# Kernel tuning notes

Measured on AMD Instinct MI355X. Metric: run time of the kernel, lower is better.

Reference implementation:

```python
"""Two-layer hybrid decoder trunk (causal).

Layer 0 (even): one combined input projection feeds two parallel head groups,
  A = HGRN2 gated linear recurrence with state expansion (chunkwise form),
  B = MoBA block-sparse softmax attention (gathers the top-3 past key blocks plus
      the query's own block), partial rotary on the first quarter of head dims;
  outputs are concatenated, multiplied by a SiLU gate path of the same width,
  and mapped back by one output projection.
Layer 1 (odd): the same scheme with head groups
  C = causal depthwise conv (width 4) + Griffin RG-LRU (associative scan),
  D = RetNet multi-scale retention (chunkwise-recurrent form).
Every layer: x += mixer(RMSNorm(x)); x += CrossAttn(RMSNorm(x), RMSNorm(mem)).
Final RMSNorm.

Inputs : x (BATCH, SEQ, D_MODEL) f32, mem (BATCH, 256, D_MODEL) f32,
         positions (BATCH, SEQ) int32, plus parameters (see setup_inputs).
Output : (BATCH, SEQ, D_MODEL).
"""
import jax
import jax.numpy as jnp
from jax import lax
import numpy as np

D_MODEL = 1024
BATCH = 8
SEQ = 2048
DEPTH = 2

MEM_LEN = 256
HEAD_DIM = 128
A_HEADS = 8
B_HEADS = 8
A_WIDTH = A_HEADS * HEAD_DIM
B_WIDTH = B_HEADS * HEAD_DIM
EVEN_WIDTH = A_WIDTH + B_WIDTH
EVEN_IN = 3 * A_WIDTH + 3 * B_WIDTH + EVEN_WIDTH
C_WIDTH = D_MODEL
C_BLOCKS = 8
C_BLOCK_DIM = C_WIDTH // C_BLOCKS
CONV_WIDTH = 4
RG_C = 8.0
D_HEADS = 8
D_WIDTH = D_HEADS * HEAD_DIM
ODD_WIDTH = C_WIDTH + D_WIDTH
ODD_IN = C_WIDTH + 3 * D_WIDTH + ODD_WIDTH
HGRN_CHUNK = 32
RET_CHUNK = 64
MOBA_BLOCK = 256
MOBA_TOPK = 3
MOBA_QCHUNK = 16
ROPE_THETA = 500000.0
ROPE_DIM = HEAD_DIM // 4
RET_THETA = 10000.0
XA_HEADS = 4
XA_HEAD_DIM = 128
XA_WIDTH = XA_HEADS * XA_HEAD_DIM
N_EVEN = (DEPTH + 1) // 2
N_ODD = DEPTH // 2
EPS = 1e-6


def rms_norm(x, gain):
    xf = x.astype(jnp.float32)
    y = xf * lax.rsqrt(jnp.mean(xf * xf, axis=-1, keepdims=True) + EPS)
    return (y * gain.astype(jnp.float32)).astype(x.dtype)


def head_rms_norm(o, gain):
    H, d = o.shape[-2:]
    y = o * lax.rsqrt(jnp.mean(o * o, axis=-1, keepdims=True) + EPS)
    return y * gain.astype(jnp.float32).reshape(H, d)


def head_group_norm(o, gain, bias):
    H, d = o.shape[-2:]
    mu = jnp.mean(o, axis=-1, keepdims=True)
    var = jnp.mean(jnp.square(o - mu), axis=-1, keepdims=True)
    y = (o - mu) * lax.rsqrt(var + EPS)
    return y * gain.astype(jnp.float32).reshape(H, d) + bias.astype(jnp.float32).reshape(H, d)


def rotary(x, pos, rot_dim, theta):
    half = rot_dim // 2
    inv = theta ** (-jnp.arange(half, dtype=jnp.float32) / half)
    ang = pos.astype(jnp.float32)[..., None] * inv
    cos = jnp.cos(ang)[:, :, None, :]
    sin = jnp.sin(ang)[:, :, None, :]
    xf = x.astype(jnp.float32)
    x1, x2, rest = xf[..., :half], xf[..., half:rot_dim], xf[..., rot_dim:]
    out = jnp.concatenate([x1 * cos - x2 * sin, x2 * cos + x1 * sin, rest], axis=-1)
    return out.astype(x.dtype)


def chunk_state_scan(decay, u):
    def step(s, inp):
        dec, uc = inp
        return dec * s + uc, s
    s0 = jnp.zeros(u.shape[:2] + u.shape[3:], u.dtype)
    _, s_prev = lax.scan(step, s0, (jnp.moveaxis(decay, 2, 0), jnp.moveaxis(u, 2, 0)))
    return jnp.moveaxis(s_prev, 0, 2)


def hgrn2_chunked(q, f_logit, i, lb):
    B, S, H, d = q.shape
    n = S // HGRN_CHUNK
    def to_chunks(t):
        return t.astype(jnp.float32).reshape(B, n, HGRN_CHUNK, H, d).transpose(0, 3, 1, 2, 4)
    lbb = lb.astype(jnp.float32)[None, :, None, None, :]
    f = lbb + (1.0 - lbb) * jax.nn.sigmoid(to_chunks(f_logit))
    k = 1.0 - f
    qc, vc = to_chunks(q), to_chunks(i)
    b = jnp.cumsum(jnp.log(f), axis=3)
    b_last = b[:, :, :, -1:, :]
    q_dec = qc * jnp.exp(b)
    k_inv = k * jnp.exp(-b)
    k_end = k * jnp.exp(b_last - b)
    causal = jnp.tril(jnp.ones((HGRN_CHUNK, HGRN_CHUNK), bool))
    att = jnp.where(causal, jnp.einsum('bhncd,bhnsd->bhncs', q_dec, k_inv), 0.0)
    o_intra = jnp.einsum('bhncs,bhnsv->bhncv', att, vc)
    u = jnp.einsum('bhnsd,bhnsv->bhndv', k_end, vc)
    decay = jnp.exp(b_last[:, :, :, 0, :])[..., None]
    s_prev = chunk_state_scan(decay, u)
    o_inter = jnp.einsum('bhncd,bhndv->bhncv', q_dec, s_prev)
    return (o_intra + o_inter).transpose(0, 2, 3, 1, 4).reshape(B, S, H, d)


def moba_attention(q, k, v):
    B, S, H, d = q.shape
    nb = -(-S // MOBA_BLOCK)
    s_pad = nb * MOBA_BLOCK
    n_sel = min(MOBA_TOPK, nb - 1)
    n_chunks = s_pad // MOBA_QCHUNK
    scale = d ** -0.5
    def to_bhsd(t):
        t = t.astype(jnp.float32).transpose(0, 2, 1, 3)
        return jnp.pad(t, ((0, 0), (0, 0), (0, s_pad - S), (0, 0)))
    q, k, v = to_bhsd(q), to_bhsd(k), to_bhsd(v)
    k_blocks = k.reshape(B, H, nb, MOBA_BLOCK, d)
    v_blocks = v.reshape(B, H, nb, MOBA_BLOCK, d)
    if n_sel > 0:
        k_mean = jnp.mean(k_blocks, axis=3)
        gate = jnp.einsum('bhsd,bhnd->bhsn', q, k_mean)
        q_block = jnp.arange(s_pad) // MOBA_BLOCK
        fully_past = jnp.arange(nb)[None, :] < q_block[:, None]
        gate = jnp.where(fully_past, gate, -jnp.inf)
        top_val, top_idx = lax.top_k(gate, n_sel)
        sel_valid = jnp.isfinite(top_val)
    else:
        top_idx = jnp.zeros((B, H, s_pad, 0), jnp.int32)
        sel_valid = jnp.zeros((B, H, s_pad, 0), bool)
    def per_chunk(t):
        return jnp.moveaxis(t.reshape(B, H, n_chunks, MOBA_QCHUNK, *t.shape[3:]), 2, 0)
    b_ix = jnp.arange(B)[:, None, None, None]
    h_ix = jnp.arange(H)[None, :, None, None]
    n_gather = n_sel * MOBA_BLOCK
    def attend(args):
        c, qc, idx, valid = args
        start = c * MOBA_QCHUNK
        own = start // MOBA_BLOCK
        k_own = lax.dynamic_slice_in_dim(k, own * MOBA_BLOCK, MOBA_BLOCK, axis=2)
        v_own = lax.dynamic_slice_in_dim(v, own * MOBA_BLOCK, MOBA_BLOCK, axis=2)
        q_pos = start + jnp.arange(MOBA_QCHUNK)
        k_pos = own * MOBA_BLOCK + jnp.arange(MOBA_BLOCK)
        s_own = jnp.einsum('bhqd,bhjd->bhqj', qc, k_own) * scale
        s_own = jnp.where(k_pos[None, :] <= q_pos[:, None], s_own, -jnp.inf)
        k_sel = k_blocks[b_ix, h_ix, idx]
        v_sel = v_blocks[b_ix, h_ix, idx]
        s_sel = jnp.einsum('bhqd,bhqnjd->bhqnj', qc, k_sel) * scale
        s_sel = jnp.where(valid[..., None], s_sel, -jnp.inf)
        p = jax.nn.softmax(jnp.concatenate([s_sel.reshape(B, H, MOBA_QCHUNK, n_gather), s_own], axis=-1), axis=-1)
        p_sel = p[..., :n_gather].reshape(B, H, MOBA_QCHUNK, n_sel, MOBA_BLOCK)
        p_own = p[..., n_gather:]
        return jnp.einsum('bhqnj,bhqnjd->bhqd', p_sel, v_sel) + jnp.einsum('bhqj,bhjd->bhqd', p_own, v_own)
    out = lax.map(attend, (jnp.arange(n_chunks), per_chunk(q), per_chunk(top_idx), per_chunk(sel_valid)))
    out = jnp.moveaxis(out, 0, 2).reshape(B, H, s_pad, d)[:, :, :S]
    return out.transpose(0, 2, 1, 3)


def rglru_branch(cx, conv_w, conv_b, wa, ba, wx, bx, lam):
    B, S, C = cx.shape
    xc = lax.conv_general_dilated(cx, conv_w[:, None, :], window_strides=(1,),
                                  padding=[(CONV_WIDTH - 1, 0)],
                                  dimension_numbers=('NWC', 'WIO', 'NWC'),
                                  feature_group_count=C)
    xf = xc.astype(jnp.float32) + conv_b.astype(jnp.float32)
    xb = xf.reshape(B, S, C_BLOCKS, C_BLOCK_DIM)
    r = jax.nn.sigmoid(jnp.einsum('bshi,hij->bshj', xb, wa.astype(jnp.float32)).reshape(B, S, C) + ba.astype(jnp.float32))
    ig = jax.nn.sigmoid(jnp.einsum('bshi,hij->bshj', xb, wx.astype(jnp.float32)).reshape(B, S, C) + bx.astype(jnp.float32))
    log_a = -RG_C * r * jax.nn.softplus(-lam.astype(jnp.float32))
    a = jnp.exp(log_a)
    u = jnp.sqrt(-jnp.expm1(2.0 * log_a)) * ig * xf
    def combine(left, right):
        a1, b1 = left
        a2, b2 = right
        return a1 * a2, a2 * b1 + b2
    _, h = lax.associative_scan(combine, (a, u), axis=1)
    return h


def retention_chunked(q, k, v, pos):
    B, S, H, d = q.shape
    n = S // RET_CHUNK
    q = rotary(q, pos, d, RET_THETA)
    k = rotary(k, pos, d, RET_THETA)
    def to_chunks(t):
        return t.astype(jnp.float32).reshape(B, n, RET_CHUNK, H, d).transpose(0, 3, 1, 2, 4)
    qc, kc, vc = to_chunks(q), to_chunks(k) * (d ** -0.5), to_chunks(v)
    log_g = jnp.log(1.0 - 2.0 ** (-5.0 - jnp.arange(H, dtype=jnp.float32)))
    idx = jnp.arange(RET_CHUNK, dtype=jnp.float32)
    diff = idx[:, None] - idx[None, :]
    dmask = jnp.where(diff >= 0, jnp.exp(jnp.maximum(diff, 0.0) * log_g[:, None, None]), 0.0)
    att = jnp.einsum('bhncd,bhnsd->bhncs', qc, kc) * dmask[None, :, None]
    o_intra = jnp.einsum('bhncs,bhnsv->bhncv', att, vc)
    q_dec = qc * jnp.exp((idx + 1.0)[None, :] * log_g[:, None])[None, :, None, :, None]
    k_end = kc * jnp.exp((RET_CHUNK - 1.0 - idx)[None, :] * log_g[:, None])[None, :, None, :, None]
    u = jnp.einsum('bhnsd,bhnsv->bhndv', k_end, vc)
    chunk_decay = jnp.broadcast_to(jnp.exp(RET_CHUNK * log_g)[None, :, None, None, None], (1, H, n, 1, 1))
    s_prev = chunk_state_scan(chunk_decay, u)
    o_inter = jnp.einsum('bhncd,bhndv->bhncv', q_dec, s_prev)
    return (o_intra + o_inter).transpose(0, 2, 3, 1, 4).reshape(B, S, H, d)


def even_mixer(xn, pos, lb, w_in, hgrn_gain, w_out):
    B, S, _ = xn.shape
    h = jnp.einsum('bsd,de->bse', xn, w_in)
    splits = np.cumsum([A_WIDTH] * 3 + [B_WIDTH] * 3).tolist()
    aq, af, ai, bq, bk, bv, z = jnp.split(h, splits, axis=-1)
    def heads(t):
        return t.reshape(B, S, -1, HEAD_DIM)
    oa = hgrn2_chunked(heads(aq), heads(af), heads(ai), lb.reshape(A_HEADS, HEAD_DIM))
    oa = head_rms_norm(oa, hgrn_gain)
    ob = moba_attention(rotary(heads(bq), pos, ROPE_DIM, ROPE_THETA),
                        rotary(heads(bk), pos, ROPE_DIM, ROPE_THETA), heads(bv))
    y = jnp.concatenate([oa.reshape(B, S, A_WIDTH), ob.reshape(B, S, B_WIDTH)], axis=-1).astype(xn.dtype)
    y = y * jax.nn.silu(z)
    return jnp.einsum('bse,ed->bsd', y, w_out)


def odd_mixer(xn, pos, w_in, conv_w, conv_b, wa, ba, wx, bx, lam, ret_gain, ret_bias, w_out):
    B, S, _ = xn.shape
    h = jnp.einsum('bsd,de->bse', xn, w_in)
    splits = np.cumsum([C_WIDTH] + [D_WIDTH] * 3).tolist()
    cx, dq, dk, dv, z = jnp.split(h, splits, axis=-1)
    oc = rglru_branch(cx, conv_w, conv_b, wa, ba, wx, bx, lam)
    def heads(t):
        return t.reshape(B, S, D_HEADS, HEAD_DIM)
    od = head_group_norm(retention_chunked(heads(dq), heads(dk), heads(dv), pos), ret_gain, ret_bias)
    y = jnp.concatenate([oc, od.reshape(B, S, D_WIDTH)], axis=-1).astype(xn.dtype)
    y = y * jax.nn.silu(z)
    return jnp.einsum('bse,ed->bsd', y, w_out)


def memory_cross_attention(xn, mem, mem_gain, wq, wkv, wo):
    B, S, _ = xn.shape
    M = mem.shape[1]
    mn = rms_norm(mem, mem_gain)
    q = jnp.einsum('bsd,de->bse', xn, wq).reshape(B, S, XA_HEADS, XA_HEAD_DIM)
    kv = jnp.einsum('bmd,de->bme', mn, wkv)
    k, v = jnp.split(kv, 2, axis=-1)
    k = k.reshape(B, M, XA_HEADS, XA_HEAD_DIM)
    v = v.reshape(B, M, XA_HEADS, XA_HEAD_DIM)
    s = jnp.einsum('bqhd,bkhd->bhqk', q.astype(jnp.float32), k.astype(jnp.float32)) * (XA_HEAD_DIM ** -0.5)
    p = jax.nn.softmax(s, axis=-1)
    o = jnp.einsum('bhqk,bkhd->bqhd', p, v.astype(jnp.float32)).reshape(B, S, XA_WIDTH).astype(xn.dtype)
    return jnp.einsum('bse,ed->bsd', o, wo)


def setup_inputs(seed: int = 0) -> dict:
    key = jax.random.key(seed)
    ks = jax.random.split(key, 26)
    def w(k, shape, fan_in, scale=1.0):
        return jax.random.normal(k, shape, jnp.float32) * (scale * fan_in ** -0.5)
    def gain(k, shape):
        return 1.0 + 0.02 * jax.random.normal(k, shape, jnp.float32)
    def small(k, shape):
        return 0.02 * jax.random.normal(k, shape, jnp.float32)
    x = jax.random.normal(ks[0], (BATCH, SEQ, D_MODEL), jnp.float32)
    mem = jax.random.normal(ks[1], (BATCH, MEM_LEN, D_MODEL), jnp.float32)
    offsets = jax.random.randint(ks[2], (BATCH, 1), 0, 4096, dtype=jnp.int32)
    positions = (jnp.arange(SEQ, dtype=jnp.int32)[None, :] + offsets).astype(jnp.int32)
    u = jax.random.uniform(ks[16], (N_ODD, C_WIDTH), jnp.float32, minval=0.9, maxval=0.999)
    a0 = u ** (1.0 / RG_C)
    lam = jnp.log(a0) - jnp.log1p(-a0)
    return {
        'x': x,
        'mem': mem,
        'positions': positions,
        'hgrn_lb_logits': 0.5 * jax.random.normal(ks[3], (DEPTH + 1, A_WIDTH), jnp.float32),
        'ev_norm': gain(ks[4], (N_EVEN, D_MODEL)),
        'ev_w_in': w(ks[5], (N_EVEN, D_MODEL, EVEN_IN), D_MODEL),
        'ev_hgrn_gain': gain(ks[6], (N_EVEN, A_WIDTH)),
        'ev_w_out': w(ks[7], (N_EVEN, EVEN_WIDTH, D_MODEL), EVEN_WIDTH),
        'od_norm': gain(ks[8], (N_ODD, D_MODEL)),
        'od_w_in': w(ks[9], (N_ODD, D_MODEL, ODD_IN), D_MODEL),
        'od_conv_w': w(ks[10], (N_ODD, CONV_WIDTH, C_WIDTH), CONV_WIDTH),
        'od_conv_b': small(ks[11], (N_ODD, C_WIDTH)),
        'od_rg_wa': w(ks[12], (N_ODD, C_BLOCKS, C_BLOCK_DIM, C_BLOCK_DIM), C_BLOCK_DIM),
        'od_rg_ba': small(ks[13], (N_ODD, C_WIDTH)),
        'od_rg_wx': w(ks[14], (N_ODD, C_BLOCKS, C_BLOCK_DIM, C_BLOCK_DIM), C_BLOCK_DIM),
        'od_rg_bx': small(ks[15], (N_ODD, C_WIDTH)),
        'od_rg_lambda': lam,
        'od_ret_gain': gain(ks[17], (N_ODD, D_WIDTH)),
        'od_ret_bias': small(ks[18], (N_ODD, D_WIDTH)),
        'od_w_out': w(ks[19], (N_ODD, ODD_WIDTH, D_MODEL), ODD_WIDTH),
        'xa_norm': gain(ks[20], (DEPTH, D_MODEL)),
        'xa_mem_norm': gain(ks[21], (DEPTH, D_MODEL)),
        'xa_wq': w(ks[22], (DEPTH, D_MODEL, XA_WIDTH), D_MODEL),
        'xa_wkv': w(ks[23], (DEPTH, D_MODEL, 2 * XA_WIDTH), D_MODEL),
        'xa_wo': w(ks[24], (DEPTH, XA_WIDTH, D_MODEL), XA_WIDTH),
        'final_norm': gain(ks[25], (D_MODEL,)),
    }


def reference(x, mem, positions, hgrn_lb_logits, ev_norm, ev_w_in, ev_hgrn_gain, ev_w_out,
              od_norm, od_w_in, od_conv_w, od_conv_b, od_rg_wa, od_rg_ba, od_rg_wx, od_rg_bx,
              od_rg_lambda, od_ret_gain, od_ret_bias, od_w_out,
              xa_norm, xa_mem_norm, xa_wq, xa_wkv, xa_wo, final_norm):
    lb_all = jnp.cumsum(jax.nn.softmax(hgrn_lb_logits.astype(jnp.float32), axis=0), axis=0)
    for layer in range(DEPTH):
        if layer % 2 == 0:
            e = layer // 2
            x = x + even_mixer(rms_norm(x, ev_norm[e]), positions, lb_all[layer],
                               ev_w_in[e], ev_hgrn_gain[e], ev_w_out[e])
        else:
            o = layer // 2
            x = x + odd_mixer(rms_norm(x, od_norm[o]), positions, od_w_in[o], od_conv_w[o], od_conv_b[o],
                              od_rg_wa[o], od_rg_ba[o], od_rg_wx[o], od_rg_bx[o], od_rg_lambda[o],
                              od_ret_gain[o], od_ret_bias[o], od_w_out[o])
        x = x + memory_cross_attention(rms_norm(x, xa_norm[layer]), mem, xa_mem_norm[layer],
                                       xa_wq[layer], xa_wkv[layer], xa_wo[layer])
    return rms_norm(x, final_norm)
```

## Files before the change

kernel.hip:

```cpp
#include <hip/hip_runtime.h>
#include <cstdio>
#include <cstdint>
#include <math.h>

#define LAS __attribute__((address_space(3)))
#define GAS __attribute__((address_space(1)))
typedef unsigned short bf16_t;
typedef short bf16x8 __attribute__((ext_vector_type(8)));
typedef float f32x4 __attribute__((ext_vector_type(4)));
typedef float f32x2 __attribute__((ext_vector_type(2)));
typedef unsigned u32x4 __attribute__((ext_vector_type(4)));
typedef unsigned u32x2 __attribute__((ext_vector_type(2)));
typedef __bf16 bf16x2_t __attribute__((ext_vector_type(2)));

constexpr int DM = 1024, SEQ = 2048, NB = 8, MEML = 256, HD = 128, MROWS = NB * SEQ;
constexpr float EPS = 1e-6f;
constexpr float QK_SCALE = 0.08838834764831845f;
constexpr float LOG2E = 1.4426950408889634f;

constexpr size_t MiB = 1u << 20;
constexpr size_t WS_CTL = 0, CTL_ZERO_BYTES = 1 * MiB;
constexpr size_t WS_WEIN = 1 * MiB;
constexpr size_t WS_WOIN = 17 * MiB;
constexpr size_t WS_WEOUT = 29 * MiB;
constexpr size_t WS_WOOUT = 33 * MiB;
constexpr size_t WS_WXQ = 37 * MiB;
constexpr size_t WS_WXKV = 39 * MiB;
constexpr size_t WS_WXO = 43 * MiB;
constexpr size_t WS_WRG = 45 * MiB;
constexpr size_t WS_XAKV = 46 * MiB;
constexpr size_t WS_MISC = 54 * MiB;
constexpr size_t WS_MN = 55 * MiB;
constexpr size_t WS_XB = 63 * MiB;
constexpr size_t WS_H0 = 95 * MiB, WS_H1 = 127 * MiB, WS_H2 = 159 * MiB, WS_Y = 191 * MiB;
constexpr size_t WS_ST = 223 * MiB;
constexpr size_t WS_END = 255 * MiB;
constexpr size_t HSTRIDE = 32 * MiB / 2;
constexpr int CW_BAR = 4096;
constexpr size_t CTL_KMS = 512 * 1024;
constexpr size_t CTL_SSQ = 256 * 1024;

constexpr int RING_BYTES = 131072, MISC_OFF = RING_BYTES + 320, PTR_OFF = RING_BYTES + 512  , GD_OFF = RING_BYTES + 1024  , LDS_BYTES = 147456;
constexpr int NWAVES = 8, NTHR = 512;

#define __hip_atomic_fetch_add_(p, v) (void)__hip_atomic_fetch_add((p), (v), __ATOMIC_RELAXED, __HIP_MEMORY_SCOPE_AGENT)
#define RLX_AGENT __ATOMIC_RELAXED, __HIP_MEMORY_SCOPE_AGENT
#define LDS_WAIT() asm volatile("s_waitcnt lgkmcnt(0)" ::: "memory")
__device__ __forceinline__ unsigned pk2(float lo, float hi) { f32x2 v = {lo, hi}; bf16x2_t b = __builtin_convertvector(v, bf16x2_t); return __builtin_bit_cast(unsigned, b); }
__device__ __forceinline__ float bf2f(bf16_t v) { return __uint_as_float(((unsigned)v) << 16); }
__device__ __forceinline__ bf16_t f2bf(float f) { return (bf16_t)(pk2(f, 0.f) & 0xffffu); }
typedef unsigned long long u64;
__device__ __forceinline__ unsigned uni32(unsigned v) { return (unsigned)__builtin_amdgcn_readfirstlane((int)v); }
__device__ __forceinline__ u64 uni64(u64 v) { return ((u64)uni32((unsigned)(v >> 32)) << 32) | uni32((unsigned)v); }
__device__ __forceinline__ float unif(float v) { return __uint_as_float(uni32(__float_as_uint(v))); }
__device__ __forceinline__ void lds_barrier() { asm volatile("s_waitcnt lgkmcnt(0)" ::: "memory"); __builtin_amdgcn_s_barrier(); asm volatile("" ::: "memory"); }
__device__ __forceinline__ float wave_sum(float v) {
#pragma unroll
    for (int o = 1; o < 64; o <<= 1) v += __shfl_xor(v, o);
    return v;
}
__device__ __forceinline__ float wave_max(float v) {
#pragma unroll
    for (int o = 1; o < 64; o <<= 1) v = fmaxf(v, __shfl_xor(v, o));
    return v;
}
__device__ __forceinline__ float sigmoidf_(float x) { return __builtin_amdgcn_rcpf(1.f + __expf(-x)); }
__device__ __forceinline__ float siluf_(float x) { return x * __builtin_amdgcn_rcpf(1.f + __expf(-x)); }

namespace pg8 {
constexpr int BM = 256, BK = 64, HALF = 128, HTB = HALF * BK * 2, STAGE_BYTES = 8 * HTB, NXCD = 8, WGM = 8;
__device__ __forceinline__ int lds_byte(int r, int c) { const int st = (r >> 4) * 2 + (c >> 5), rr = r & 15, cc = c & 31, ob = rr * 64 + cc * 2; return st * 1024 + (ob ^ (((ob >> 9) & 1) << 5)); }
__device__ __forceinline__ void stage_rc(int b, int& R, int& C) { const int st = b / 1024, sb = b % 1024, swz = sb ^ (((sb >> 9) & 1) << 5); R = (st >> 1) * 16 + swz / 64; C = (st & 1) * 32 + (swz % 64) / 2; }
__device__ __forceinline__ int perm32(int rho) { const int n = rho >> 4, i = rho & 15; return 8 * (i >> 2) + 4 * n + (i & 3); }

struct Unit { int g, pm, pn; };
struct GD {
    const GAS bf16_t* A; const GAS bf16_t* Bt; int nM, nN;
    int kind;
    GAS bf16_t* O; int ldc; int split_cols; long split_stride; int silu_t;
    const GAS float* ssq_r; float scale;
    const GAS float* base; GAS float* out; GAS bf16_t* xb; GAS float* ssq_w; int nunits; int diag; const GAS float* rope; GAS float* kms; int zshift; int pad2_;
};
struct Sched {
    int G, c;
    __device__ __forceinline__ bool next(int i, Unit& u, const LAS GD* gd) const {
        const int n0 = (int)uni32((unsigned)gd[0].nunits), n1 = (int)uni32((unsigned)gd[1].nunits);
        if ((int)uni32((unsigned)gd[0].zshift) < 0) {
            long Lp = (long)(i >> 1) * G + c; if (Lp >= (long)n0) return false;
            u.g = i & 1; int wgid = (int)Lp; const int nM = (int)uni32((unsigned)gd[0].nM), nN = (int)uni32((unsigned)gd[0].nN);
            { const int q = n0 / NXCD, r = n0 % NXCD, xcd = wgid % NXCD, off = wgid / NXCD; wgid = (xcd < r ? xcd * (q + 1) : r * (q + 1) + (xcd - r) * q) + off; }
            const int nig = WGM * nN, gid = wgid / nig, fm = gid * WGM, gsz = (nM - fm) < WGM ? (nM - fm) : WGM;
            u.pm = fm + ((wgid % nig) % gsz); u.pn = (wgid % nig) / gsz; return true;
        }
        long L = (long)i * G + c; if (L >= (long)(n0 + n1)) return false;
        const int g = (L >= n0) ? 1 : 0; u.g = g;
        int wgid = (int)L - (g ? n0 : 0); const int nwg = g ? n1 : n0, nM = (int)uni32((unsigned)gd[g].nM), nN = (int)uni32((unsigned)gd[g].nN);
        { const int q = nwg / NXCD, r = nwg % NXCD, xcd = wgid % NXCD, off = wgid / NXCD; wgid = (xcd < r ? xcd * (q + 1) : r * (q + 1) + (xcd - r) * q) + off; }
        if (g && (int)uni32((unsigned)gd[1].diag)) { const int l = wgid >> 5, r = wgid & 31; u.pm = l * 8 + (r & 7); u.pn = l * 4 + (r >> 3); return true; }
        const int nig = WGM * nN, gid = wgid / nig, fm = gid * WGM, gsz = (nM - fm) < WGM ? (nM - fm) : WGM;
        u.pm = fm + ((wgid % nig) % gsz); u.pn = (wgid % nig) / gsz; return true;
    }
};

template <bool BASE16  , bool WOUT  >
__device__ __forceinline__ void epilogue(const f32x4 (&acc)[2][2][4][2], const LAS GD* dl, const Unit& u, int wr, int wc, int fr, int fq) {
    GD d;
    d.kind = (int)uni32((unsigned)dl->kind);
    if (d.kind == 0) { d.O = (GAS bf16_t*)uni64((u64)dl->O); d.ldc = (int)uni32((unsigned)dl->ldc); d.split_cols = (int)uni32((unsigned)dl->split_cols); d.split_stride = (long)uni64((u64)dl->split_stride);
        d.silu_t = (int)uni32((unsigned)dl->silu_t); d.ssq_r = (const GAS float*)uni64((u64)dl->ssq_r); d.scale = unif(dl->scale); d.rope = (const GAS float*)uni64((u64)dl->rope); d.kms = (GAS float*)uni64((u64)dl->kms); d.zshift = (int)uni32((unsigned)dl->zshift); }
    else { d.base = (const GAS float*)uni64((u64)dl->base); d.out = (GAS float*)uni64((u64)dl->out); d.xb = (GAS bf16_t*)uni64((u64)dl->xb); d.ssq_w = (GAS float*)uni64((u64)dl->ssq_w); }
    const int row0 = u.pm * BM + wr * 64 + fr;
    if (d.kind == 0) {
        int colt = u.pn * BM; GAS bf16_t* base = d.O; bool act = false; int tsp = -1;
        if (d.split_cols) { const int t = colt / d.split_cols; base += (size_t)t * d.split_stride; colt -= t * d.split_cols; act = (t == d.silu_t); tsp = t; if (act) base += (size_t)d.zshift * d.split_stride; }
        const int col0 = colt + wc * 32 + 8 * fq;
        const bool do_rope = (d.rope != nullptr) && (tsp == 0 || tsp == 1) && (wc == 0);
        const bool do_km = (d.rope != nullptr) && (tsp == 1);
        float cs_[2][2][4];
#pragma unroll
        for (int bj = 0; bj < 2; ++bj)
#pragma unroll
            for (int n = 0; n < 2; ++n)
#pragma unroll
                for (int e = 0; e < 4; ++e) cs_[bj][n][e] = 0.f;
        float rsv[8];
        { const GAS float* sq_ = d.ssq_r ? d.ssq_r : (const GAS float*)d.O;
#pragma unroll
          for (int it = 0; it < 8; ++it) rsv[it] = sq_[row0 + (it >> 2) * HALF + (it & 3) * 16];
          const bool hs_ = d.ssq_r != nullptr;
#pragma unroll
          for (int it = 0; it < 8; ++it) { const float r_ = d.scale * rsqrtf(fabsf(rsv[it]) * (1.f / 1024.f) + EPS); rsv[it] = hs_ ? r_ : d.scale; } }
#define EPI0_ROWS(ROPE_) do { \
        f32x4 tcn[4]; \
        if (ROPE_) { const GAS f32x4* tp = (const GAS f32x4*)(d.rope + (size_t)row0 * 32 + 16 * (fq & 1)); \
_Pragma("unroll") \
            for (int q4 = 0; q4 < 4; ++q4) tcn[q4] = tp[q4]; } \
_Pragma("unroll") \
        for (int ai = 0; ai < 2; ++ai) \
_Pragma("unroll") \
            for (int m = 0; m < 4; ++m) { \
                const int row = row0 + ai * HALF + m * 16; \
                const float rs = rsv[ai * 4 + m]; \
                GAS bf16_t* rowp = base + (size_t)row * d.ldc + col0; \
                f32x4 tc[4]; \
                if (ROPE_) { \
_Pragma("unroll") \
                    for (int q4 = 0; q4 < 4; ++q4) tc[q4] = tcn[q4]; \
                    if (ai * 4 + m < 7) { const int rown = row0 + ((ai * 4 + m + 1) >> 2) * HALF + ((ai * 4 + m + 1) & 3) * 16; const GAS f32x4* tp = (const GAS f32x4*)(d.rope + (size_t)rown * 32 + 16 * (fq & 1)); \
_Pragma("unroll") \
                        for (int q4 = 0; q4 < 4; ++q4) tcn[q4] = tp[q4]; } } \
_Pragma("unroll") \
                for (int bj = 0; bj < 2; ++bj) { \
                    f32x4 v0 = acc[ai][bj][m][0] * rs, v1 = acc[ai][bj][m][1] * rs; \
                    if (act) { \
_Pragma("unroll") \
                        for (int e = 0; e < 4; ++e) { v0[e] = siluf_(v0[e]); v1[e] = siluf_(v1[e]); } \
                    } \
                    if (ROPE_) { \
                        const float sg = (fq < 2) ? -1.f : 1.f; \
_Pragma("unroll") \
                        for (int e = 0; e < 4; ++e) { \
                            const float p0 = __shfl_xor(v0[e], 32), p1 = __shfl_xor(v1[e], 32); \
                            const float c0 = tc[e >> 1][2 * (e & 1)], s0 = tc[e >> 1][2 * (e & 1) + 1], c1 = tc[2 + (e >> 1)][2 * (e & 1)], s1 = tc[2 + (e >> 1)][2 * (e & 1) + 1]; \
                            v0[e] = v0[e] * c0 + sg * p0 * s0; v1[e] = v1[e] * c1 + sg * p1 * s1; \
                        } \
                    } \
                    if (do_km) { \
_Pragma("unroll") \
                        for (int e = 0; e < 4; ++e) { cs_[bj][0][e] += v0[e]; cs_[bj][1][e] += v1[e]; } \
                    } \
                    u32x4 w; w.x = pk2(v0[0], v0[1]); w.y = pk2(v0[2], v0[3]); w.z = pk2(v1[0], v1[1]); w.w = pk2(v1[2], v1[3]); \
                    *(GAS u32x4*)(rowp + bj * HALF) = w; \
                } \
            } \
        } while (0)
        if (do_rope) EPI0_ROWS(true); else EPI0_ROWS(false);
#undef EPI0_ROWS
        if (do_km) {
            GAS float* kp = d.kms + (size_t)u.pm * DM + colt + wc * 32 + 8 * fq;
#pragma unroll
            for (int bj = 0; bj < 2; ++bj)
#pragma unroll
                for (int n = 0; n < 2; ++n)
#pragma unroll
                    for (int e = 0; e < 4; ++e) { float v = cs_[bj][n][e]; v += __shfl_xor(v, 1); v += __shfl_xor(v, 2); v += __shfl_xor(v, 4); v += __shfl_xor(v, 8);
                        if (fr == 0) __hip_atomic_fetch_add_(kp + bj * HALF + 4 * n + e, v); }
        }
    } else {
        const int col0 = u.pn * BM + wc * 32 + 8 * fq;
        f32x4 bq[3][2][2] = {};
#define EPI_BLOAD(set_, it_) do { const size_t offn_ = (size_t)(row0 + ((it_) >> 2) * HALF + ((it_) & 3) * 16) * DM + col0; \
            _Pragma("unroll") for (int bj = 0; bj < 2; ++bj) { \
                if (BASE16) { const u32x4 w_ = *(const GAS u32x4*)((const GAS bf16_t*)d.base + offn_ + bj * HALF); bq[set_][bj][0] = __builtin_bit_cast(f32x4, w_); } \
                else { bq[set_][bj][0] = *(const GAS f32x4*)(d.base + offn_ + bj * HALF); bq[set_][bj][1] = *(const GAS f32x4*)(d.base + offn_ + bj * HALF + 4); } } } while (0)
        EPI_BLOAD(0, 0); EPI_BLOAD(1, 1);
#pragma unroll
        for (int ai = 0; ai < 2; ++ai)
#pragma unroll
            for (int m = 0; m < 4; ++m) {
                const int row = row0 + ai * HALF + m * 16;
                const size_t off = (size_t)row * DM + col0;
                float s = 0.f;
                f32x4 bc[2][2];
#pragma unroll
                for (int bj = 0; bj < 2; ++bj) { bc[bj][0] = bq[(ai * 4 + m) % 3][bj][0]; bc[bj][1] = bq[(ai * 4 + m) % 3][bj][1]; }
                if (ai * 4 + m < 6) EPI_BLOAD((ai * 4 + m + 2) % 3, ai * 4 + m + 2);
#pragma unroll
                for (int bj = 0; bj < 2; ++bj) {
                    f32x4 b0 = bc[bj][0], b1 = bc[bj][1];
                    if (BASE16) { const u32x4 w_ = __builtin_bit_cast(u32x4, bc[bj][0]);
                        b0 = (f32x4){__uint_as_float(w_.x << 16), __uint_as_float(w_.x & 0xffff0000u), __uint_as_float(w_.y << 16), __uint_as_float(w_.y & 0xffff0000u)};
                        b1 = (f32x4){__uint_as_float(w_.z << 16), __uint_as_float(w_.z & 0xffff0000u), __uint_as_float(w_.w << 16), __uint_as_float(w_.w & 0xffff0000u)}; }
                    const f32x4 v0 = acc[ai][bj][m][0] + b0, v1 = acc[ai][bj][m][1] + b1;
                    if (WOUT) { *(GAS f32x4*)(d.out + off + bj * HALF) = v0; *(GAS f32x4*)(d.out + off + bj * HALF + 4) = v1; }
                    if (d.kind == 2) {
                        u32x4 w; w.x = pk2(v0[0], v0[1]); w.y = pk2(v0[2], v0[3]); w.z = pk2(v1[0], v1[1]); w.w = pk2(v1[2], v1[3]);
                        *(GAS u32x4*)(d.xb + off + bj * HALF) = w;
                        s += (v0[0] * v0[0] + v0[1] * v0[1]) + (v0[2] * v0[2] + v0[3] * v0[3]) + (v1[0] * v1[0] + v1[1] * v1[1]) + (v1[2] * v1[2] + v1[3] * v1[3]);
                    }
                }
                if (d.kind == 2) {
                    s += __shfl_xor(s, 16); s += __shfl_xor(s, 32);
                    if (fq == 0) __hip_atomic_fetch_add_(d.ssq_w + row, s);
                }
                asm volatile("" ::: "memory");
            }
#undef EPI_BLOAD
    }
}

__device__ __forceinline__ void epilogue_fin(f32x4 (&acc)[2][2][4][2], const LAS GD* dl, const Unit& u, int wr, int wc, int fr, int fq) {
    GD d;
    d.base = (const GAS float*)uni64((u64)dl->base); d.out = (GAS float*)uni64((u64)dl->out); d.ssq_w = (GAS float*)uni64((u64)dl->ssq_w);
    d.ssq_r = (const GAS float*)uni64((u64)dl->ssq_r); d.kms = (GAS float*)uni64((u64)dl->kms);
    const int row0 = u.pm * BM + wr * 64 + fr;
    {
        const unsigned col0 = (unsigned)(u.pn * BM + wc * 32 + 8 * fq), off0 = (unsigned)row0 * DM + col0;
        u32x4 bn[2];
#pragma unroll
        for (int bj = 0; bj < 2; ++bj) bn[bj] = *(const GAS u32x4*)((const GAS bf16_t*)d.base + (off0 + bj * HALF));
#pragma unroll
        for (int ai = 0; ai < 2; ++ai)
#pragma unroll
            for (int m = 0; m < 4; ++m) {
                float s_ = 0.f;
                u32x4 bc[2];
#pragma unroll
                for (int bj = 0; bj < 2; ++bj) bc[bj] = bn[bj];
                if (ai * 4 + m < 7) { const unsigned offn = off0 + (unsigned)(((ai * 4 + m + 1) >> 2) * HALF + ((ai * 4 + m + 1) & 3) * 16) * DM;
#pragma unroll
                    for (int bj = 0; bj < 2; ++bj) bn[bj] = *(const GAS u32x4*)((const GAS bf16_t*)d.base + (offn + bj * HALF)); }
#pragma unroll
                for (int bj = 0; bj < 2; ++bj) {
                    const u32x4 w_ = bc[bj];
                    const f32x4 b0 = (f32x4){__uint_as_float(w_.x << 16), __uint_as_float(w_.x & 0xffff0000u), __uint_as_float(w_.y << 16), __uint_as_float(w_.y & 0xffff0000u)};
                    const f32x4 b1 = (f32x4){__uint_as_float(w_.z << 16), __uint_as_float(w_.z & 0xffff0000u), __uint_as_float(w_.w << 16), __uint_as_float(w_.w & 0xffff0000u)};
                    f32x4 v0 = acc[ai][bj][m][0] + b0, v1 = acc[ai][bj][m][1] + b1;
                    asm volatile("" : "+v"(v0), "+v"(v1));
                    s_ += (v0[0] * v0[0] + v0[1] * v0[1]) + (v0[2] * v0[2] + v0[3] * v0[3]) + (v1[0] * v1[0] + v1[1] * v1[1]) + (v1[2] * v1[2] + v1[3] * v1[3]);
                    acc[ai][bj][m][0] = v0; acc[ai][bj][m][1] = v1;
                }
                s_ += __shfl_xor(s_, 16); s_ += __shfl_xor(s_, 32);
                if (fq == 0) __hip_atomic_fetch_add_(d.ssq_w + (unsigned)(row0 + ai * HALF + m * 16), s_);
                asm volatile("" ::: "memory");
            }
        asm volatile("s_waitcnt vmcnt(0)" ::: "memory");
        __syncthreads();
        if (wr == 0 && wc == 0 && fr == 0 && fq == 0) {
            GAS unsigned* cnt = (GAS unsigned*)d.kms + 16 * u.pm;
            __builtin_amdgcn_fence(__ATOMIC_RELEASE, "agent"); asm volatile("s_waitcnt vmcnt(0)" ::: "memory");
            (void)__hip_atomic_fetch_add(cnt, 1u, __ATOMIC_RELAXED, __HIP_MEMORY_SCOPE_AGENT);
            unsigned sp_ = 0u; while (__hip_atomic_load(cnt, __ATOMIC_RELAXED, __HIP_MEMORY_SCOPE_AGENT) < 4u && ++sp_ < (1u << 22)) __builtin_amdgcn_s_sleep(1);
            __builtin_amdgcn_fence(__ATOMIC_ACQUIRE, "agent"); asm volatile("s_waitcnt vmcnt(0)" ::: "memory");
        }
        __syncthreads();
        f32x4 gm[2][2]; float rsv[8];
#pragma unroll
        for (int bj = 0; bj < 2; ++bj) { gm[bj][0] = *(const GAS f32x4*)(d.ssq_r + (col0 + bj * HALF)); gm[bj][1] = *(const GAS f32x4*)(d.ssq_r + (col0 + bj * HALF + 4)); }
#pragma unroll
        for (int it = 0; it < 8; ++it) rsv[it] = __hip_atomic_load(d.ssq_w + (unsigned)(row0 + (it >> 2) * HALF + (it & 3) * 16), __ATOMIC_RELAXED, __HIP_MEMORY_SCOPE_AGENT);
#pragma unroll
        for (int it = 0; it < 8; ++it) rsv[it] = rsqrtf(rsv[it] * (1.f / 1024.f) + EPS);
#pragma unroll
        for (int ai = 0; ai < 2; ++ai)
#pragma unroll
            for (int m = 0; m < 4; ++m) {
                const unsigned off = off0 + (unsigned)(ai * HALF + m * 16) * DM;
                const float rs = rsv[ai * 4 + m];
#pragma unroll
                for (int bj = 0; bj < 2; ++bj) {
                    *(GAS f32x4*)(d.out + (off + bj * HALF)) = acc[ai][bj][m][0] * rs * gm[bj][0]; *(GAS f32x4*)(d.out + (off + bj * HALF + 4)) = acc[ai][bj][m][1] * rs * gm[bj][1]; }
            }
    }
}

template <bool ALIGN_EPI, bool SP2, bool FUSE_FIN = false, bool BASE16 = false, bool WOUT = true>
__device__ __forceinline__ void gemm_phase(LAS unsigned char* lds, const int K, const Sched& S, const LAS GD* gd, const int tid) {
    const int wid = __builtin_amdgcn_readfirstlane(tid >> 6), lane = tid & 63, wr = wid >> 2, wc = wid & 3, fr = lane & 15, fq = lane >> 4;
    const int nt = K / BK;
    unsigned voffA[2], voffB[2];
#pragma unroll
    for (int i = 0; i < 2; ++i) { int R, C; stage_rc(tid * 16 + i * 8192, R, C); const int Rb = (R & ~31) + perm32(R & 31);
        voffA[i] = (unsigned)(R * K + C) * 2u; voffB[i] = (unsigned)(Rb * K + C) * 2u; }
    const size_t kstep = (size_t)(BK * 2);
    const size_t hstep = (size_t)HALF * K * 2;
    const size_t tstep = 2 * hstep;
    const unsigned ldsw = (unsigned)wid * 1024u;
    const int aoff = lds_byte(wr * 64 + fr, fq * 8), boff = lds_byte(wc * 32 + fr, fq * 8);
#define PG8_SA(b, h) (((b) * 2 + (h)) * HTB)
#define PG8_SB(b, h) ((4 + (b) * 2 + (h)) * HTB)
#define PG8_STAGE(bufoff, gbase, voff) do { _Pragma("unroll") for (int _i = 0; _i < 2; ++_i) \
        __builtin_amdgcn_global_load_lds((const GAS unsigned*)((const char*)(gbase) + (voff)[_i]), (LAS unsigned*)(lds + (bufoff) + ldsw + _i * 8192), 16, 0, 0); } while (0)
#define PG8_LDA(dst, b, h) do { _Pragma("unroll") for (int m = 0; m < 4; ++m) _Pragma("unroll") for (int k = 0; k < 2; ++k) dst[m][k] = *(const LAS bf16x8*)(lds + PG8_SA(b, h) + aoff + m * 2048 + k * 1024); } while (0)
#define PG8_LDB(dst, b, h) do { _Pragma("unroll") for (int n = 0; n < 2; ++n) _Pragma("unroll") for (int k = 0; k < 2; ++k) dst[n][k] = *(const LAS bf16x8*)(lds + PG8_SB(b, h) + boff + n * 2048 + k * 1024); } while (0)
#define PG8_MMA(ai, bj, At, Bt) do { __builtin_amdgcn_s_setprio(1); _Pragma("unroll") for (int m = 0; m < 4; ++m) _Pragma("unroll") for (int n = 0; n < 2; ++n) _Pragma("unroll") for (int k = 0; k < 2; ++k) \
        acc[ai][bj][m][n] = __builtin_amdgcn_mfma_f32_16x16x32_bf16(Bt[n][k], At[m][k], acc[ai][bj][m][n], 0, 0, 0); __builtin_amdgcn_s_setprio(0); } while (0)
#define PG8_WAIT_V(n) asm volatile("s_waitcnt vmcnt(" #n ")" ::: "memory")
#define PG8_WAIT_L(n) asm volatile("s_waitcnt lgkmcnt(" #n ")" ::: "memory")
#define PG8_BAR __builtin_amdgcn_s_barrier()
#define PG8_SCHED __builtin_amdgcn_sched_barrier(0)
#define PG8_UA(u) ((const char*)uni64((u64)gd[(u).g].A) + (size_t)(u).pm * tstep)
#define PG8_UB(u) ((const char*)uni64((u64)gd[(u).g].Bt) + (size_t)(u).pn * tstep)
    Unit cur, nxt; int ui = 0; bool fin_pend = false;
    if (!S.next(0, cur, gd)) return;
    f32x4 acc[2][2][4][2];
#pragma unroll
    for (int a = 0; a < 2; ++a)
#pragma unroll
        for (int b = 0; b < 2; ++b)
#pragma unroll
            for (int m = 0; m < 4; ++m)
#pragma unroll
                for (int n = 0; n < 2; ++n) acc[a][b][m][n] = (f32x4){0.f, 0.f, 0.f, 0.f};
    bf16x8 At[4][2], B0[2][2], B1[2][2];
    const char* cA = PG8_UA(cur); const char* cB = PG8_UB(cur);
    if constexpr (SP2) {
        PG8_STAGE(PG8_SB(0, 0), cB, voffB); PG8_STAGE(PG8_SB(0, 1), cB + hstep, voffB); PG8_STAGE(PG8_SA(0, 0), cA, voffA); PG8_STAGE(PG8_SA(0, 1), cA + hstep, voffA);
        if (wr == 1) PG8_BAR;
        PG8_WAIT_V(2); PG8_BAR;
        PG8_STAGE(PG8_SB(1, 0), cB + kstep, voffB); PG8_STAGE(PG8_SA(1, 0), cA + kstep, voffA); PG8_STAGE(PG8_SB(1, 1), cB + hstep + kstep, voffB);
        PG8_WAIT_V(6); PG8_BAR;
    } else {
        PG8_STAGE(PG8_SB(0, 0), cB, voffB); PG8_STAGE(PG8_SA(0, 0), cA, voffA); PG8_STAGE(PG8_SB(0, 1), cB + hstep, voffB); PG8_STAGE(PG8_SA(0, 1), cA + hstep, voffA);
        if (wr == 1) PG8_BAR;
        PG8_WAIT_V(4); PG8_BAR;
        PG8_STAGE(PG8_SB(1, 0), cB + kstep, voffB); PG8_STAGE(PG8_SA(1, 0), cA + kstep, voffA); PG8_STAGE(PG8_SB(1, 1), cB + hstep + kstep, voffB);
        PG8_WAIT_V(6); PG8_BAR;
    }
    for (;;) {
        const bool has_next = S.next(ui + 1, nxt, gd);
        const char* nA = has_next ? PG8_UA(nxt) : cA; const char* nB = has_next ? PG8_UB(nxt) : cB;
        for (int t = 0; t < nt; t += 2) {
            const bool last = (t == nt - 2);
            const char* a1 = cA + (size_t)(t + 1) * kstep;
            const char* a2 = last ? nA : cA + (size_t)(t + 2) * kstep; const char* b2 = last ? nB : cB + (size_t)(t + 2) * kstep;
            const char* a3 = a2 + kstep; const char* b3 = b2 + kstep;
            if constexpr (SP2) {
            PG8_LDB(B0, 0, 0); PG8_LDB(B1, 0, 1); PG8_SCHED; PG8_LDA(At, 0, 0); PG8_STAGE(PG8_SA(1, 1), a1 + hstep, voffA);
            PG8_WAIT_V(8); PG8_WAIT_L(0); PG8_BAR; PG8_MMA(0, 0, At, B0); PG8_MMA(0, 1, At, B1); PG8_BAR; PG8_SCHED;
            PG8_LDA(At, 0, 1); PG8_STAGE(PG8_SB(0, 0), b2, voffB); PG8_STAGE(PG8_SB(0, 1), b2 + hstep, voffB); PG8_STAGE(PG8_SA(0, 0), a2, voffA);
            PG8_WAIT_V(8); PG8_WAIT_L(0); PG8_BAR; PG8_MMA(1, 0, At, B0); PG8_MMA(1, 1, At, B1); PG8_BAR; PG8_SCHED;
            PG8_LDB(B0, 1, 0); PG8_LDB(B1, 1, 1); PG8_SCHED; PG8_LDA(At, 1, 0); PG8_STAGE(PG8_SA(0, 1), a2 + hstep, voffA);
            PG8_WAIT_V(8); PG8_WAIT_L(0); PG8_BAR; PG8_MMA(0, 0, At, B0); PG8_MMA(0, 1, At, B1); PG8_BAR; PG8_SCHED;
            PG8_LDA(At, 1, 1); PG8_STAGE(PG8_SB(1, 0), b3, voffB); PG8_STAGE(PG8_SB(1, 1), b3 + hstep, voffB); PG8_STAGE(PG8_SA(1, 0), a3, voffA);
            PG8_WAIT_V(8); PG8_WAIT_L(0); PG8_BAR; PG8_MMA(1, 0, At, B0); PG8_MMA(1, 1, At, B1); PG8_BAR; PG8_SCHED;
            } else {
            PG8_LDB(B0, 0, 0); PG8_SCHED; PG8_LDA(At, 0, 0); PG8_STAGE(PG8_SA(1, 1), a1 + hstep, voffA);
            PG8_WAIT_L(8); PG8_BAR; PG8_WAIT_L(0); PG8_MMA(0, 0, At, B0); PG8_BAR; PG8_SCHED;
            PG8_LDB(B1, 0, 1); PG8_STAGE(PG8_SB(0, 0), b2, voffB);
            PG8_BAR; PG8_WAIT_L(0); PG8_MMA(0, 1, At, B1); PG8_BAR;
            PG8_LDA(At, 0, 1); PG8_STAGE(PG8_SA(0, 0), a2, voffA);
            PG8_BAR; PG8_WAIT_L(0); PG8_MMA(1, 0, At, B0); PG8_BAR; PG8_SCHED;
            PG8_STAGE(PG8_SB(0, 1), b2 + hstep, voffB);
            PG8_WAIT_V(6); PG8_BAR; PG8_MMA(1, 1, At, B1); PG8_BAR;
            PG8_LDB(B0, 1, 0); PG8_SCHED; PG8_LDA(At, 1, 0); PG8_STAGE(PG8_SA(0, 1), a2 + hstep, voffA);
            PG8_WAIT_L(8); PG8_BAR; PG8_WAIT_L(0); PG8_MMA(0, 0, At, B0); PG8_BAR; PG8_SCHED;
            PG8_LDB(B1, 1, 1); PG8_STAGE(PG8_SB(1, 0), b3, voffB);
            PG8_BAR; PG8_WAIT_L(0); PG8_MMA(0, 1, At, B1); PG8_BAR;
            PG8_LDA(At, 1, 1); PG8_STAGE(PG8_SA(1, 0), a3, voffA);
            PG8_BAR; PG8_WAIT_L(0); PG8_MMA(1, 0, At, B0); PG8_BAR; PG8_SCHED;
            PG8_STAGE(PG8_SB(1, 1), b3 + hstep, voffB);
            PG8_WAIT_V(6); PG8_BAR; PG8_MMA(1, 1, At, B1); PG8_BAR;
            }
        }
        const bool epi = (int)uni32((unsigned)gd[cur.g].kind) >= 0;
        if (epi) {
            if constexpr (ALIGN_EPI) { if (wr == 0) PG8_BAR; }
            if (FUSE_FIN && (int)uni32((unsigned)gd[cur.g].kind) == 4) fin_pend = true;
            else {
                epilogue<BASE16, WOUT>(acc, gd + cur.g, cur, wr, wc, fr, fq);
#pragma unroll
                for (int a = 0; a < 2; ++a)
#pragma unroll
                    for (int b = 0; b < 2; ++b)
#pragma unroll
                        for (int m = 0; m < 4; ++m)
#pragma unroll
                            for (int n = 0; n < 2; ++n) acc[a][b][m][n] = (f32x4){0.f, 0.f, 0.f, 0.f};
            }
        }
        if (!has_next) break;
        cur = nxt; cA = nA; cB = nB; ++ui;
        if (epi) { if constexpr (ALIGN_EPI) { if (wr == 1) PG8_BAR; } }
    }
    PG8_WAIT_V(0);
    if constexpr (!ALIGN_EPI) { if (wr == 0) PG8_BAR; }
    PG8_BAR;
    if constexpr (FUSE_FIN) { if (fin_pend) epilogue_fin(acc, gd + cur.g, cur, wr, wc, fr, fq); }
#undef PG8_SA
#undef PG8_SB
#undef PG8_STAGE
#undef PG8_LDA
#undef PG8_LDB
#undef PG8_MMA
#undef PG8_WAIT_V
#undef PG8_WAIT_L
#undef PG8_BAR
#undef PG8_SCHED
#undef PG8_UA
#undef PG8_UB
}
}

#define XB_TMO      128
#define XB_XCNT(j)  (256  + 64 * (j))
#define XB_XSUB(j)  (1280 + 64 * (j))
#define XB_XGEN(j)  (2304 + 64 * (j))
#define XB_TOP      3328
#define XB_TOPGEN   3392
#define XCD_BAR_WORDS 3456
#define XB_SPIN_CAP (1u << 18)
__device__ __forceinline__ unsigned xb_ld(GAS unsigned* p)              { return __hip_atomic_load(p, __ATOMIC_RELAXED, __HIP_MEMORY_SCOPE_AGENT); }
__device__ __forceinline__ unsigned xb_add(GAS unsigned* p, unsigned v) { return __hip_atomic_fetch_add(p, v, __ATOMIC_RELAXED, __HIP_MEMORY_SCOPE_AGENT); }
__device__ __forceinline__ unsigned xb_xcc_id() { return (unsigned)__builtin_amdgcn_s_getreg((3 << 11) | 20) & 0xFu; }
#define XB_SPIN(cond, bar) do { unsigned _sp = 0; while (cond) { __builtin_amdgcn_s_sleep(1); \
    if ((++_sp & 255u) == 0u) { if (xb_ld(&(bar)[XB_TMO])) break; if (_sp > XB_SPIN_CAP) { __hip_atomic_fetch_add_(&(bar)[XB_TMO], 1u); break; } } } } while (0)
struct XcdBarrier { GAS unsigned* bar; unsigned x; volatile LAS unsigned* st; int wave; };
__device__ __forceinline__ XcdBarrier xcd_barrier_post(GAS unsigned* bar, volatile LAS unsigned* st) {
    XcdBarrier b; b.bar = bar; b.x = xb_xcc_id(); b.st = st;
    if (threadIdx.x == 0) (void)xb_add(&bar[XB_XCNT(b.x)], 1u);
    return b;
}
__device__ __forceinline__ void xcd_barrier_complete(GAS unsigned* bar, unsigned x, unsigned& nloc, unsigned& nx) {
    const unsigned G = gridDim.x * gridDim.y * gridDim.z;
    unsigned sum, cnt, mine, sp = 0u;
    for (;;) {
        sum = 0u; cnt = 0u; mine = 0u;
#pragma unroll
        for (unsigned j = 0; j < 16; ++j) { const unsigned c = xb_ld(&bar[XB_XCNT(j)]); sum += c; cnt += (c > 0u) ? 1u : 0u; mine = (j == x) ? c : mine; }
        if (sum == G) break;
        __builtin_amdgcn_s_sleep(1);
        if ((++sp & 255u) == 0u) { if (xb_ld(&bar[XB_TMO])) break; if (sp > XB_SPIN_CAP) { __hip_atomic_fetch_add_(&bar[XB_TMO], 1u); break; } }
    }
    nloc = mine > 0u ? mine : 1u; nx = cnt > 0u ? cnt : 1u;
}
__device__ __forceinline__ void xcd_barrier(const XcdBarrier& b) {
    asm volatile("s_waitcnt vmcnt(0)" ::: "memory");
    __syncthreads();
    int ln; asm volatile("v_mbcnt_lo_u32_b32 %0, -1, 0\n\tv_mbcnt_hi_u32_b32 %0, -1, %0" : "=&v"(ln));
    if (b.wave == 0 && ln == 0) {
        GAS unsigned* bar = b.bar; asm volatile("" : "+s"(bar));
        __builtin_amdgcn_s_waitcnt(0);
        unsigned nloc = b.st[0], nx = b.st[1];
        if (nloc == 0u) { xcd_barrier_complete(bar, b.x, nloc, nx); b.st[0] = nloc; b.st[1] = nx; }
        const unsigned old = xb_add(&bar[XB_XSUB(b.x)], 1u);
        const unsigned gen = old / nloc;
        if (old + 1u == (gen + 1u) * nloc) {
            __builtin_amdgcn_fence(__ATOMIC_RELEASE, "agent");
            asm volatile("s_waitcnt vmcnt(0)" ::: "memory");
            const unsigned og = xb_add(&bar[XB_TOP], 1u);
            const unsigned tg = og / nx;
            if (og + 1u == (tg + 1u) * nx) xb_add(&bar[XB_TOPGEN], 1u);
            else XB_SPIN(xb_ld(&bar[XB_TOPGEN]) == tg, bar);
            __builtin_amdgcn_fence(__ATOMIC_ACQUIRE, "agent");
            xb_add(&bar[XB_XGEN(b.x)], 1u);
            asm volatile("s_waitcnt vmcnt(0)" ::: "memory");
        } else {
            XB_SPIN(xb_ld(&bar[XB_XGEN(b.x)]) == gen, bar);
            __builtin_amdgcn_fence(__ATOMIC_ACQUIRE, "agent");
            asm volatile("s_waitcnt vmcnt(0)" ::: "memory");
        }
    }
    __syncthreads();
}

struct Args { const void* in[26]; float* out; unsigned char* ws; int ph_lo, ph_hi; };
enum { I_X = 0, I_MEM, I_POS, I_LBL, I_EVN, I_EVWIN, I_EVGAIN, I_EVWOUT, I_ODN, I_ODWIN, I_CW, I_CB, I_WA, I_BA, I_WX, I_BX, I_LAM, I_RGAIN, I_RBIAS, I_ODWOUT,
       I_XAN, I_XAMN, I_XAWQ, I_XAWKV, I_XAWO, I_FIN };

__device__ __forceinline__ void tr_item(const GAS float* W, int ldw, int k0, int nsrc, GAS bf16_t* WT, int ldt, int ndst, int kdst, const GAS float* gain, LAS float* scr, int lane) {
    const int n4 = lane & 15, kq = lane >> 4;
    f32x4 v[16];
#pragma unroll
    for (int i = 0; i < 16; ++i) v[i] = *(const GAS f32x4*)(W + (size_t)(k0 + kq + 4 * i) * ldw + nsrc + 4 * n4);
#pragma unroll
    for (int i = 0; i < 16; ++i) { const int kk = kq + 4 * i; f32x4 x = v[i]; if (gain) x = x * gain[k0 + kk];
        *(LAS f32x4*)(scr + kk * 64 + ((4 * n4 + 8 * (kk >> 3)) & 63)) = x; }
    LDS_WAIT(); asm volatile("" ::: "memory");
    const int c = lane & 7;
#pragma unroll
    for (int j = 0; j < 8; ++j) { const int n = (lane >> 3) + 8 * j; const LAS float* s = scr + (8 * c) * 64 + ((n + 8 * c) & 63);
        u32x4 o; o.x = pk2(s[0 * 64], s[1 * 64]); o.y = pk2(s[2 * 64], s[3 * 64]); o.z = pk2(s[4 * 64], s[5 * 64]); o.w = pk2(s[6 * 64], s[7 * 64]);
        *(GAS u32x4*)(WT + (size_t)(ndst + n) * ldt + kdst + 8 * c) = o; }
    LDS_WAIT(); asm volatile("" ::: "memory");
}
__device__ __forceinline__ bool tr_seg(int& r, const GAS float* W, int ldw, int K, int nsrc0, int ncols, GAS bf16_t* WT, int ndst0, const GAS float* gain, LAS float* scr, int lane) {
    const int nblk = ncols / 64, items = (K / 64) * nblk;
    if (r >= items) { r -= items; return false; }
    const int kb = r / nblk, nb = r % nblk;
    tr_item(W, ldw, 64 * kb, nsrc0 + 64 * nb, WT, K, ndst0 + 64 * nb, 64 * kb, gain, scr, lane);
    return true;
}
__device__ __forceinline__ void rms_row_bf16(const GAS float* xrow, const GAS float* gain, GAS bf16_t* orow, int lane) {
    const GAS f32x4* xr = (const GAS f32x4*)xrow + lane; const GAS f32x4* gr = (const GAS f32x4*)gain + lane;
    f32x4 v[4]; float s = 0.f;
#pragma unroll
    for (int j = 0; j < 4; ++j) { v[j] = xr[64 * j]; s += (v[j].x * v[j].x + v[j].y * v[j].y) + (v[j].z * v[j].z + v[j].w * v[j].w); }
    const float r = rsqrtf(wave_sum(s) * (1.f / DM) + EPS);
    GAS u32x2* o8 = (GAS u32x2*)orow + lane;
#pragma unroll
    for (int j = 0; j < 4; ++j) { const f32x4 g = gr[64 * j]; u32x2 w; w.x = pk2(v[j].x * r * g.x, v[j].y * r * g.y); w.y = pk2(v[j].z * r * g.z, v[j].w * r * g.w); o8[64 * j] = w; }
}

__device__ __forceinline__ void rms_row2_bf16(const GAS float* xa, const GAS float* xb, const GAS float* gain, GAS bf16_t* oa, GAS bf16_t* ob, int lane) {
    const GAS f32x4* pa = (const GAS f32x4*)xa + lane; const GAS f32x4* pb = (const GAS f32x4*)xb + lane; const GAS f32x4* gr = (const GAS f32x4*)gain + lane;
    f32x4 va[4], vb[4]; float sa = 0.f, sb = 0.f;
#pragma unroll
    for (int j = 0; j < 4; ++j) { va[j] = pa[64 * j]; vb[j] = pb[64 * j]; }
#pragma unroll
    for (int j = 0; j < 4; ++j) { sa += (va[j].x * va[j].x + va[j].y * va[j].y) + (va[j].z * va[j].z + va[j].w * va[j].w); sb += (vb[j].x * vb[j].x + vb[j].y * vb[j].y) + (vb[j].z * vb[j].z + vb[j].w * vb[j].w); }
    const float ra = rsqrtf(wave_sum(sa) * (1.f / DM) + EPS), rb = rsqrtf(wave_sum(sb) * (1.f / DM) + EPS);
    GAS u32x2* o8a = (GAS u32x2*)oa + lane; GAS u32x2* o8b = (GAS u32x2*)ob + lane;
#pragma unroll
    for (int j = 0; j < 4; ++j) { const f32x4 g = gr[64 * j]; u32x2 w; w.x = pk2(va[j].x * ra * g.x, va[j].y * ra * g.y); w.y = pk2(va[j].z * ra * g.z, va[j].w * ra * g.w); o8a[64 * j] = w;
        w.x = pk2(vb[j].x * rb * g.x, vb[j].y * rb * g.y); w.y = pk2(vb[j].z * rb * g.z, vb[j].w * rb * g.w); o8b[64 * j] = w; }
}
enum { PH_PRO = 0, PH_GEMM_A0, PH_HGRN_A, PH_HGRN, PH_GEMM_B0, PH_MOBA, PH_OUT_B0, PH_XQ0, PH_XATT0, PH_XO0,
       PH_GEMM_D1, PH_RET_A, PH_RET, PH_GEMM_C1, PH_RGLRU, PH_OUT_C1, PH_XQ1, PH_XATT1, PH_XO1, PH_FIN, PH_COUNT };

__device__ __forceinline__ const GAS void* lds_ptr(const LAS u64* p) { return (const GAS void*)uni64(*p); }
#define INP(i) ((const GAS float*)lds_ptr(ptab + (i)))
#define WSDEF GAS unsigned char* ws = (GAS unsigned char*)lds_ptr(ptab + 27); (void)ws
#define OUTDEF GAS float* out = (GAS float*)lds_ptr(ptab + 26)
#define HDEF GAS bf16_t* H0 = (GAS bf16_t*)(ws + WS_H0); GAS bf16_t* H1 = (GAS bf16_t*)(ws + WS_H1); GAS bf16_t* H2 = (GAS bf16_t*)(ws + WS_H2); GAS bf16_t* Y = (GAS bf16_t*)(ws + WS_Y); (void)H0; (void)H1; (void)H2; (void)Y


namespace att {
typedef float f32x16 __attribute__((ext_vector_type(16)));
typedef short s16x4 __attribute__((ext_vector_type(4)));
constexpr int KOFF = 0, VOFF = 32768, SCR_OFF = 65536;
__device__ __forceinline__ f32x16 mfma32(bf16x8 a, bf16x8 b, f32x16 c) { return __builtin_amdgcn_mfma_f32_32x32x16_bf16(a, b, c, 0, 0, 0); }
__device__ __forceinline__ u32x2 vtr(const LAS unsigned char* p) { return __builtin_bit_cast(u32x2, __builtin_amdgcn_ds_read_tr16_b64_v4i16((LAS s16x4*)p)); }
__device__ __forceinline__ bf16x8 cat2(u32x2 lo, u32x2 hh) { u32x4 w; w.x = lo.x; w.y = lo.y; w.z = hh.x; w.w = hh.y; return __builtin_bit_cast(bf16x8, w); }
__device__ __forceinline__ float max3f(float a, float b, float c) { float r; asm("v_max3_f32 %0, %1, %2, %3" : "=v"(r) : "v"(a), "v"(b), "v"(c)); return r; }
__device__ __forceinline__ float max2f(float a, float b) { float r; asm("v_max_f32_e32 %0, %1, %2" : "=v"(r) : "v"(a), "v"(b)); return r; }
__device__ __forceinline__ float xhalf_max(float m) { auto rr = __builtin_amdgcn_permlane32_swap(__float_as_uint(m), __float_as_uint(m), false, false); return max2f(__uint_as_float(rr[0]), __uint_as_float(rr[1])); }
__device__ __forceinline__ float xhalf_sum(float m) { auto rr = __builtin_amdgcn_permlane32_swap(__float_as_uint(m), __float_as_uint(m), false, false); return __uint_as_float(rr[0]) + __uint_as_float(rr[1]); }

template <int MODE, int KN = 4>
__device__ __forceinline__ void attn_unit(LAS unsigned char* lds, const int tid, const GAS bf16_t* Qg, const int ldq, const float sc,
                                          const GAS bf16_t* Kg, const GAS bf16_t* Vg, const int ldkv, const int qb, const GAS float* kmean,
                                          GAS bf16_t* Og, const int ldo, const GAS bf16_t* Zg) {
    const int lane = tid & 63, wave = __builtin_amdgcn_readfirstlane(tid >> 6), q32 = lane & 31, hi = lane >> 5;
    const int qrow = wave * 32 + q32;
    bf16x8 qf[8];
    { const GAS bf16_t* qp = Qg + (size_t)qrow * ldq + 8 * hi;
#pragma unroll
      for (int ks = 0; ks < 8; ++ks) qf[ks] = *(const GAS bf16x8*)(qp + 16 * ks); }
    const int drow = wave * 8 + (lane >> 4), dpc = lane & 15;
    const int ksrc0 = (dpc ^ (drow & 15)) * 8, ksrc1 = (dpc ^ ((drow + 4) & 15)) * 8;
    const int vsrc0 = ((((dpc >> 2) ^ (drow & 3)) << 2) | (dpc & 3)) * 8, vsrc1 = ((((dpc >> 2) ^ ((drow + 4) & 3)) << 2) | (dpc & 3)) * 8;
    const int ntiles = MODE == 1 ? 4 * (qb + 1) : 4;
#define ATT_KROW(tt) (MODE == 1 ? ((((tt) < 4) ? qb : ((tt) >> 2) - 1) * 256 + 64 * ((tt) & 3)) : 64 * (tt))
#define ATT_DMA(tt, buf) do { const size_t r0 = (size_t)(ATT_KROW(tt) + drow) * ldkv; LAS unsigned char* kd = lds + KOFF + (buf) * 16384 + wave * 2048; LAS unsigned char* vd = lds + VOFF + (buf) * 16384 + wave * 2048; \
        __builtin_amdgcn_global_load_lds((const GAS unsigned*)(Kg + r0 + ksrc0), (LAS unsigned*)kd, 16, 0, 0); __builtin_amdgcn_global_load_lds((const GAS unsigned*)(Kg + r0 + (size_t)4 * ldkv + ksrc1), (LAS unsigned*)(kd + 1024), 16, 0, 0); \
        __builtin_amdgcn_global_load_lds((const GAS unsigned*)(Vg + r0 + vsrc0), (LAS unsigned*)vd, 16, 0, 0); __builtin_amdgcn_global_load_lds((const GAS unsigned*)(Vg + r0 + (size_t)4 * ldkv + vsrc1), (LAS unsigned*)(vd + 1024), 16, 0, 0); } while (0)
    ATT_DMA(0, 0);
    unsigned selmask = 0u;
    if (MODE == 1) {
        LAS float* km = (LAS float*)(lds + SCR_OFF);
        for (int i = tid; i < 8 * 128; i += NTHR) km[i] = kmean[(i >> 7) * DM + (i & 127)] * (1.f / 256.f);
        __syncthreads();
        float g[8];
#pragma unroll
        for (int n = 0; n < 8; ++n) g[n] = 0.f;
#pragma unroll
        for (int ks = 0; ks < 8; ++ks) {
            float qv[8];
#pragma unroll
            for (int j = 0; j < 8; ++j) qv[j] = bf2f((bf16_t)qf[ks][j]);
#pragma unroll
            for (int n = 0; n < 8; ++n) {
                const f32x4 k0 = *(const LAS f32x4*)(km + n * 128 + 16 * ks + 8 * hi), k1 = *(const LAS f32x4*)(km + n * 128 + 16 * ks + 8 * hi + 4);
                g[n] += (qv[0] * k0[0] + qv[1] * k0[1]) + (qv[2] * k0[2] + qv[3] * k0[3]) + (qv[4] * k1[0] + qv[5] * k1[1]) + (qv[6] * k1[2] + qv[7] * k1[3]);
            }
        }
#pragma unroll
        for (int n = 0; n < 8; ++n) { g[n] = xhalf_sum(g[n]); if (n >= qb) g[n] = -INFINITY; }
        const int nsel = qb < 3 ? qb : 3;
#pragma unroll
        for (int i = 0; i < 3; ++i) {
            int best = 0; float bv = -INFINITY;
#pragma unroll
            for (int n = 0; n < 8; ++n) if (g[n] > bv) { bv = g[n]; best = n; }
            if (i < nsel) selmask |= 1u << best;
#pragma unroll
            for (int n = 0; n < 8; ++n) if (n == best) g[n] = -INFINITY;
        }
    }
    int kaddr[8];
#pragma unroll
    for (int ks = 0; ks < 8; ++ks) kaddr[ks] = q32 * 256 + (((2 * ks + hi) ^ (q32 & 15)) << 4);
    int vaddr[4];
    { const int x = (lane >> 2) & 3, rowl = 4 * hi + ((lane >> 2) & 3);
#pragma unroll
      for (int dvt = 0; dvt < 4; ++dvt) vaddr[dvt] = rowl * 256 + ((dvt ^ x) << 6) + 32 * ((lane >> 4) & 1) + 8 * (lane & 3); }
    f32x16 o[4];
#pragma unroll
    for (int d = 0; d < 4; ++d)
#pragma unroll
        for (int r = 0; r < 16; ++r) o[d][r] = 0.f;
    float m_run = -1e30f, l_run = 0.f;
    asm volatile("s_waitcnt vmcnt(0)" ::: "memory");
    __syncthreads();
    for (int tt = 0; tt < ntiles; ++tt) {
        const int buf = tt & 1;
        if (tt + 1 < ntiles) ATT_DMA(tt + 1, buf ^ 1);
        bool active = true;
        if (MODE == 1) { if (tt < 4) active = (64 * tt <= wave * 32 + 31); }
        if (active && KN >= 2) {
            const LAS unsigned char* kb = lds + KOFF + buf * 16384; const LAS unsigned char* vb = lds + VOFF + buf * 16384;
            f32x16 p0, p1;
#pragma unroll
            for (int r = 0; r < 16; ++r) { p0[r] = 0.f; p1[r] = 0.f; }
            { bf16x8 ka[8], kc[8];
#pragma unroll
              for (int ks = 0; ks < 8; ++ks) { ka[ks] = *(const LAS bf16x8*)(kb + kaddr[ks]); kc[ks] = *(const LAS bf16x8*)(kb + 8192 + kaddr[ks]); }
#pragma unroll
              for (int ks = 0; ks < 8; ++ks) { p0 = mfma32(ka[ks], qf[ks], p0); p1 = mfma32(kc[ks], qf[ks], p1); } }
            if (KN >= 3) {
            float moff = 0.f;
            if (MODE == 1) {
                if (tt < 4) {
                    const int kb0 = 64 * tt + 4 * hi;
#pragma unroll
                    for (int r = 0; r < 16; ++r) { const int kk = kb0 + (r & 3) + 8 * (r >> 2); if (kk > qrow) p0[r] = -INFINITY; if (kk + 32 > qrow) p1[r] = -INFINITY; }
                } else if (!((selmask >> ((tt >> 2) - 1)) & 1u)) moff = -INFINITY;
            }
            float mt, mb;
            { float a = max3f(p0[0], p0[1], p1[0]), b = max3f(p0[2], p0[3], p1[1]); a = max3f(a, p1[2], p1[3]);
#pragma unroll
              for (int r = 4; r < 16; r += 4) { a = max3f(a, p0[r], p0[r + 1]); b = max3f(b, p0[r + 2], p0[r + 3]); a = max3f(a, p1[r], p1[r + 1]); b = max3f(b, p1[r + 2], p1[r + 3]); }
              mt = max2f(a, b) + moff; mb = 0.f; (void)mb; }
            mt = xhalf_max(mt) * sc;
            if (__any(mt > m_run + 8.f)) {
                const float mn = fmaxf(m_run, mt); const float alpha = __builtin_amdgcn_exp2f(m_run - mn);
#pragma unroll
                for (int d = 0; d < 4; ++d)
#pragma unroll
                    for (int r = 0; r < 16; ++r) o[d][r] *= alpha;
                l_run *= alpha; m_run = mn;
            }
            float ls = 0.f;
            const float nm = moff - m_run;
#pragma unroll
            for (int r = 0; r < 16; ++r) { p0[r] = __builtin_amdgcn_exp2f(fmaf(p0[r], sc, nm)); p1[r] = __builtin_amdgcn_exp2f(fmaf(p1[r], sc, nm)); ls += p0[r] + p1[r]; }
            l_run += ls;
            if (KN >= 4) {
            bf16x8 pa[2][2];
#pragma unroll
            for (int s2 = 0; s2 < 2; ++s2) {
                u32x4 w0, w1;
                w0.x = pk2(p0[8 * s2 + 0], p0[8 * s2 + 1]); w0.y = pk2(p0[8 * s2 + 2], p0[8 * s2 + 3]); w0.z = pk2(p0[8 * s2 + 4], p0[8 * s2 + 5]); w0.w = pk2(p0[8 * s2 + 6], p0[8 * s2 + 7]);
                w1.x = pk2(p1[8 * s2 + 0], p1[8 * s2 + 1]); w1.y = pk2(p1[8 * s2 + 2], p1[8 * s2 + 3]); w1.z = pk2(p1[8 * s2 + 4], p1[8 * s2 + 5]); w1.w = pk2(p1[8 * s2 + 6], p1[8 * s2 + 7]);
                pa[0][s2] = __builtin_bit_cast(bf16x8, w0); pa[1][s2] = __builtin_bit_cast(bf16x8, w1);
            }
#define ATT_VLOAD(dst, g) do { _Pragma("unroll") for (int dvt = 0; dvt < 4; ++dvt) { const LAS unsigned char* vp = vb + vaddr[dvt] + (((g) >> 1) * 32 + ((g) & 1) * 16) * 256; dst[dvt] = cat2(vtr(vp), vtr(vp + 8 * 256)); } } while (0)
#define ATT_PV(src, g) do { _Pragma("unroll") for (int dvt = 0; dvt < 4; ++dvt) o[dvt] = mfma32(src[dvt], pa[(g) >> 1][(g) & 1], o[dvt]); } while (0)
            { bf16x8 vA[4], vB[4];
              ATT_VLOAD(vA, 0); ATT_VLOAD(vB, 1); ATT_PV(vA, 0); ATT_VLOAD(vA, 2); ATT_PV(vB, 1); ATT_VLOAD(vB, 3); ATT_PV(vA, 2); ATT_PV(vB, 3); }
#undef ATT_VLOAD
#undef ATT_PV
            } else { asm volatile("" :: "v"(p0), "v"(p1)); }
            } else { asm volatile("" :: "v"(p0), "v"(p1)); }
        }
        asm volatile("s_waitcnt vmcnt(0)" ::: "memory");
        __syncthreads();
    }
    const float inv = 1.f / xhalf_sum(l_run);
    GAS bf16_t* orow = Og + (size_t)qrow * ldo + 4 * hi;
    const GAS bf16_t* zrow = (Zg ? Zg : (const GAS bf16_t*)Og) + (size_t)qrow * ldo + 4 * hi;
    u32x2 zz[16];
#pragma unroll
    for (int i = 0; i < 16; ++i) zz[i] = *(const GAS u32x2*)(zrow + (i >> 2) * 32 + 8 * (i & 3));
    const bool hz = Zg != nullptr;
#pragma unroll
    for (int dvt = 0; dvt < 4; ++dvt)
#pragma unroll
        for (int g4 = 0; g4 < 4; ++g4) {
            float v0 = o[dvt][4 * g4 + 0] * inv, v1 = o[dvt][4 * g4 + 1] * inv, v2 = o[dvt][4 * g4 + 2] * inv, v3 = o[dvt][4 * g4 + 3] * inv;
            const int col = dvt * 32 + 8 * g4;
            const u32x2 z = zz[dvt * 4 + g4];
            v0 *= hz ? __uint_as_float(z.x << 16) : 1.f; v1 *= hz ? __uint_as_float(z.x & 0xffff0000u) : 1.f; v2 *= hz ? __uint_as_float(z.y << 16) : 1.f; v3 *= hz ? __uint_as_float(z.y & 0xffff0000u) : 1.f;
            u32x2 w; w.x = pk2(v0, v1); w.y = pk2(v2, v3);
            *(GAS u32x2*)(orow + col) = w;
        }
#undef ATT_KROW
#undef ATT_DMA
}
}

namespace lin {
using att::f32x16; using att::mfma32; using att::vtr; using att::xhalf_sum;
constexpr int XR = 0  , QR = 32768  , VT = 65536  , QT = 98304, KT = 114688, TOT = RING_BYTES + 2048  , EREF = TOT + 4096, ELAST = EREF + 512, SSQ = ELAST + 512, SSQ2 = SSQ + 1024, DSTG = RING_BYTES + 12288  ;
__device__ __forceinline__ int swz(int row) { return ((row & 3) << 2) | ((row >> 2) & 3); }
__device__ __forceinline__ int off16(int row, int ch) { return row * 256 + ((ch ^ swz(row)) << 4); }
__device__ __forceinline__ int offb(int row, int colbyte) { return off16(row, colbyte >> 4) + (colbyte & 15); }
__device__ __forceinline__ bf16x8 pack8(const f32x16& p, int s2) {
    u32x4 w; w.x = pk2(p[8 * s2 + 0], p[8 * s2 + 1]); w.y = pk2(p[8 * s2 + 2], p[8 * s2 + 3]); w.z = pk2(p[8 * s2 + 4], p[8 * s2 + 5]); w.w = pk2(p[8 * s2 + 6], p[8 * s2 + 7]);
    return __builtin_bit_cast(bf16x8, w);
}
__device__ __forceinline__ bf16x8 permfrag(const LAS unsigned char* tile, int R, int ks, int pb) {
    const u32x2 lo = *(const LAS u32x2*)(tile + R * 256 + (pb ^ ((2 * ks) << 4))), hh = *(const LAS u32x2*)(tile + R * 256 + (pb ^ ((2 * ks + 1) << 4)));
    u32x4 w; w.x = lo.x; w.y = lo.y; w.z = hh.x; w.w = hh.y; return __builtin_bit_cast(bf16x8, w);
}
__device__ __forceinline__ bf16x8 trfrag1(const LAS unsigned char* tile, int R, int C, int tb1) {
    return att::cat2(vtr(tile + R * 256 + (tb1 ^ (C << 6))), vtr(tile + (R + 8) * 256 + (tb1 ^ ((C << 6) | 32))));
}
__device__ __forceinline__ bf16x8 trfrag2(const LAS unsigned char* tile, int R, int C, int tb2) {
    return att::cat2(vtr(tile + R * 256 + (tb2 ^ (C << 6))), vtr(tile + (R + 4) * 256 + (tb2 ^ ((C << 6) | 16))));
}

template <int KIND  , bool PASS_B, int KN = 4>
__device__ __forceinline__ void linatt_item(LAS unsigned char* lds, const int tid, const GAS bf16_t* Qg, const GAS bf16_t* Xg, const GAS bf16_t* Vg,
                                            const GAS float* aux, const float gam, const float gsc, GAS float* Ubh, GAS float* Dbh, const int sc, GAS bf16_t* Yg, const GAS bf16_t* Zg, const GAS float* gain, const GAS float* bias) {
    const int lane = tid & 63, wave = __builtin_amdgcn_readfirstlane(tid >> 6), q32 = lane & 31, hi = lane >> 5, ct = wave & 1, dt = wave >> 1;
    const int pb_k = q32 * 256 + (swz(q32) << 4) + 8 * hi;
    const int x_ = (lane >> 2) & 3, gl_ = 2 * ((lane >> 4) & 1) + ((lane & 3) >> 1);
    const int tb1_k = (4 * hi + x_) * 256 + (x_ << 6) + ((gl_ ^ hi) << 4) + 8 * (lane & 1);
    const int tb2_k = (8 * hi + x_) * 256 + (x_ << 6) + ((gl_ ^ (2 * hi)) << 4) + 8 * (lane & 1);
    f32x16 S[4];
#pragma unroll
    for (int t = 0; t < 4; ++t)
#pragma unroll
        for (int r = 0; r < 16; ++r) S[t][r] = 0.f;
    float dprod0 = 1.f, dprod1 = 1.f;
#define LIN_DMA(chk, buf, ln) do { const int drow = wave * 8 + ((ln) >> 4), dch = (ln) & 15; const int vsr0 = (dch ^ swz(drow)) * 8, vsr1 = (dch ^ swz(drow + 4)) * 8; \
        const unsigned r0 = (unsigned)((chk) * 64 + drow) * DM; const int ld_ = (buf) * 16384 + wave * 2048; \
        __builtin_amdgcn_global_load_lds((const GAS unsigned*)(Xg + (r0 + dch * 8)), (LAS unsigned*)(lds + XR + ld_), 16, 0, 0); __builtin_amdgcn_global_load_lds((const GAS unsigned*)(Xg + (r0 + 4 * DM + dch * 8)), (LAS unsigned*)(lds + XR + ld_ + 1024), 16, 0, 0); \
        if (PASS_B) { __builtin_amdgcn_global_load_lds((const GAS unsigned*)(Qg + (r0 + dch * 8)), (LAS unsigned*)(lds + QR + ld_), 16, 0, 0); __builtin_amdgcn_global_load_lds((const GAS unsigned*)(Qg + (r0 + 4 * DM + dch * 8)), (LAS unsigned*)(lds + QR + ld_ + 1024), 16, 0, 0); } \
        __builtin_amdgcn_global_load_lds((const GAS unsigned*)(Vg + (r0 + vsr0)), (LAS unsigned*)(lds + VT + ld_), 16, 0, 0); __builtin_amdgcn_global_load_lds((const GAS unsigned*)(Vg + (r0 + 4 * DM + vsr1)), (LAS unsigned*)(lds + VT + ld_ + 1024), 16, 0, 0); } while (0)
    f32x2 lb2 = (f32x2){0.f, 0.f}; if (KIND == 0) lb2 = *(const GAS f32x2*)(aux + 2 * (tid & 63));
    { int l0 = lane; asm volatile("" : "+v"(l0)); LIN_DMA(0, 0, l0); }
    if (PASS_B) {
        u32x2 ua[16], uc[16];
#define LIN_UISSUE(dst, j_) do { const GAS bf16_t* up_ = (const GAS bf16_t*)Ubh + (size_t)(j_) * 16384 + (dt * 4 * 64 + lane) * 16; \
            _Pragma("unroll") for (int t = 0; t < 4; ++t) _Pragma("unroll") for (int g4 = 0; g4 < 4; ++g4) dst[4 * t + g4] = *(const GAS u32x2*)(up_ + t * 1024 + 4 * g4); } while (0)
#define LIN_UCOMB(src, j_) do { _Pragma("unroll") for (int t = 0; t < 4; ++t) _Pragma("unroll") for (int g4 = 0; g4 < 4; ++g4) { \
            f32x4 d4; if (KIND == 0) d4 = *(const LAS f32x4*)(lds + DSTG + ((j_) * 128 + 32 * t + 8 * g4 + 4 * hi) * 4); else d4 = (f32x4){gsc, gsc, gsc, gsc}; \
            const u32x2 ub = src[4 * t + g4]; \
            const f32x4 u4 = (f32x4){__uint_as_float(ub.x << 16), __uint_as_float(ub.x & 0xffff0000u), __uint_as_float(ub.y << 16), __uint_as_float(ub.y & 0xffff0000u)}; \
            _Pragma("unroll") for (int e = 0; e < 4; ++e) S[t][4 * g4 + e] = d4[e] * S[t][4 * g4 + e] + u4[e]; } } while (0)
        if (sc > 0) LIN_UISSUE(ua, 0);
        if (KIND == 0) {
            for (int i = tid; i < sc * 128; i += NTHR) ((LAS float*)(lds + DSTG))[i] = Dbh[i];
            lds_barrier();
        }
        for (int j = 0; j < sc; j += 2) {
            asm volatile("" ::: "memory");
            if (j + 1 < sc) LIN_UISSUE(uc, j + 1);
            asm volatile("" ::: "memory");
            LIN_UCOMB(ua, j);
            if (j + 1 < sc) {
                asm volatile("" ::: "memory");
                if (j + 2 < sc) LIN_UISSUE(ua, j + 2);
                asm volatile("" ::: "memory");
                LIN_UCOMB(uc, j + 1);
            }
        }
#undef LIN_UISSUE
#undef LIN_UCOMB
    }
    asm volatile("s_waitcnt vmcnt(0)" ::: "memory");
    lds_barrier();
#pragma unroll 1
    for (int chk = 0; chk < 4; ++chk) {
        int pb = pb_k, tb1 = tb1_k, tb2 = tb2_k, qm = q32 - 4 * hi;
        int tid_c = tid;
        asm volatile("" : "+v"(pb), "+v"(tb1), "+v"(tb2), "+v"(qm), "+v"(tid_c));
        const int bo = (chk & 1) * 16384;
        if (KIND == 0) {
            const int dkp = tid_c & 63, tg = __builtin_amdgcn_readfirstlane(tid_c >> 6);
            float pl0[8], pl1[8], kk0[8], kk1[8]; float p0 = 1.f, p1 = 1.f;
            const LAS unsigned char* xrp = lds + XR + bo + tg * 2048 + dkp * 4;
#pragma unroll
            for (int i = 0; i < 8; ++i) { const unsigned xw = *(const LAS unsigned*)(xrp + i * 256);
                const float f0 = lb2.x + (1.f - lb2.x) * sigmoidf_(__uint_as_float(xw << 16)), f1 = lb2.y + (1.f - lb2.y) * sigmoidf_(__uint_as_float(xw & 0xffff0000u));
                p0 *= f0; p1 *= f1; pl0[i] = p0; pl1[i] = p1; kk0[i] = 1.f - f0; kk1[i] = 1.f - f1; }
            *(LAS f32x2*)(lds + TOT + (tg * 128 + 2 * dkp) * 4) = (f32x2){p0, p1};
            lds_barrier();
            f32x2 T[8];
#pragma unroll
            for (int g = 0; g < 8; ++g) T[g] = *(const LAS f32x2*)(lds + TOT + (g * 128 + 2 * dkp) * 4);
            float R0 = 1.f, R1 = 1.f;
#pragma unroll
            for (int g = 0; g < 8; ++g) { const bool in = (tg < 4) ? (g >= tg && g < 4) : (g >= 4 && g < tg); if (in) { R0 *= T[g].x; R1 *= T[g].y; } }
            if (tg < 4) { R0 = __builtin_amdgcn_rcpf(R0); R1 = __builtin_amdgcn_rcpf(R1); }
            const int wb = tg * 2048 + ((dkp >> 2) << 4) + (dkp & 3) * 4;
            const LAS unsigned char* qrp = lds + QR + bo + tg * 2048 + dkp * 4;
#pragma unroll
            for (int i = 0; i < 8; ++i) { const float E0 = pl0[i] * R0, E1 = pl1[i] * R1;
                const int o = (wb ^ (swz(8 * tg + i) << 4)) + i * 256;
                *(LAS unsigned*)(lds + KT + o) = pk2(kk0[i] * __builtin_amdgcn_rcpf(E0), kk1[i] * __builtin_amdgcn_rcpf(E1));
                if (PASS_B) { const unsigned qw = *(const LAS unsigned*)(qrp + i * 256); *(LAS unsigned*)(lds + QT + o) = pk2(__uint_as_float(qw << 16) * E0, __uint_as_float(qw & 0xffff0000u) * E1); } }
            if (tg == 0) { const float er0 = (T[0].x * T[1].x) * (T[2].x * T[3].x), er1 = (T[0].y * T[1].y) * (T[2].y * T[3].y), el0 = (T[4].x * T[5].x) * (T[6].x * T[7].x), el1 = (T[4].y * T[5].y) * (T[6].y * T[7].y);
                *(LAS f32x2*)(lds + EREF + dkp * 8) = (f32x2){er0, er1}; *(LAS f32x2*)(lds + ELAST + dkp * 8) = (f32x2){el0, el1}; dprod0 *= er0 * el0; dprod1 *= er1 * el1; }
        } else {
            const int dp = tid_c & 31, tg = tid_c >> 5;
            const GAS float* cst = aux + (size_t)(chk * 64 + 4 * tg) * 128 + dp * 4;
            const float l2g = __log2f(gam);
            const LAS unsigned char* xrp = lds + XR + bo + tg * 1024 + dp * 4; const LAS unsigned char* qrp = lds + QR + bo + tg * 1024 + dp * 4;
            const int wb = tg * 1024 + (dp & 3) * 4;
#pragma unroll
            for (int i = 0; i < 4; ++i) { const int s_ = 4 * tg + i;
                const f32x4 cs = *(const GAS f32x4*)(cst + (size_t)i * 128);
                const float dq = exp2f((float)(s_ - 31) * l2g), dkf = QK_SCALE * exp2f((float)(31 - s_) * l2g);
                const int sw = ((i & 3) << 2) | (tg & 3), olo = wb + i * 256 + (((dp >> 2) ^ sw) << 4), ohi = wb + i * 256 + ((((dp >> 2) + 8) ^ sw) << 4);
                { const unsigned lo = *(const LAS unsigned*)(xrp + i * 256), hh = *(const LAS unsigned*)(xrp + i * 256 + 128);
                  const float a0 = __uint_as_float(lo << 16), a1 = __uint_as_float(lo & 0xffff0000u), b0 = __uint_as_float(hh << 16), b1 = __uint_as_float(hh & 0xffff0000u);
                  *(LAS unsigned*)(lds + KT + olo) = pk2((a0 * cs[0] - b0 * cs[1]) * dkf, (a1 * cs[2] - b1 * cs[3]) * dkf);
                  *(LAS unsigned*)(lds + KT + ohi) = pk2((b0 * cs[0] + a0 * cs[1]) * dkf, (b1 * cs[2] + a1 * cs[3]) * dkf); }
                if (PASS_B) { const unsigned lo = *(const LAS unsigned*)(qrp + i * 256), hh = *(const LAS unsigned*)(qrp + i * 256 + 128);
                  const float a0 = __uint_as_float(lo << 16), a1 = __uint_as_float(lo & 0xffff0000u), b0 = __uint_as_float(hh << 16), b1 = __uint_as_float(hh & 0xffff0000u);
                  *(LAS unsigned*)(lds + QT + olo) = pk2((a0 * cs[0] - b0 * cs[1]) * dq, (a1 * cs[2] - b1 * cs[3]) * dq);
                  *(LAS unsigned*)(lds + QT + ohi) = pk2((b0 * cs[0] + a0 * cs[1]) * dq, (b1 * cs[2] + a1 * cs[3]) * dq); } }
            if (tid_c < 128) { const float e32 = exp2f(32.f * l2g); ((LAS float*)(lds + EREF))[tid_c] = e32; ((LAS float*)(lds + ELAST))[tid_c] = e32; }
        }
        if (chk + 1 < 4) LIN_DMA(chk + 1, (chk + 1) & 1, tid_c & 63);
        lds_barrier();
        u32x2 zpre[4];
        if (PASS_B) { const GAS bf16_t* zrow_ = Zg + (size_t)(chk * 64 + ct * 32 + q32) * DM + dt * 32 + 4 * hi;
#pragma unroll
            for (int g4 = 0; g4 < 4; ++g4) zpre[g4] = *(const GAS u32x2*)(zrow_ + 8 * g4); }
#pragma unroll
        for (int t = 0; t < 4; ++t)
#pragma unroll
            for (int g4 = 0; g4 < 4; ++g4) { const f32x4 er = *(const LAS f32x4*)(lds + EREF + (32 * t + 8 * g4 + 4 * hi) * 4);
#pragma unroll
                for (int e = 0; e < 4; ++e) S[t][4 * g4 + e] *= er[e]; }
        f32x16 oT;
#pragma unroll
        for (int r = 0; r < 16; ++r) oT[r] = 0.f;
        if (PASS_B && KN >= 3) {
            bf16x8 qp[8];
#pragma unroll
            for (int ks = 0; ks < 8; ++ks) qp[ks] = permfrag(lds + QT, ct * 32, ks, pb);
#pragma unroll
            for (int st = 0; st < 2; ++st) {
                if (st <= ct) {
                    f32x16 p;
#pragma unroll
                    for (int r = 0; r < 16; ++r) p[r] = 0.f;
                    bf16x8 kf[8];
#pragma unroll
                    for (int ks = 0; ks < 8; ++ks) kf[ks] = permfrag(lds + KT, st * 32, ks, pb);
#pragma unroll
                    for (int ks = 0; ks < 8; ++ks) p = mfma32(kf[ks], qp[ks], p);
                    if (st == ct) {
#pragma unroll
                        for (int r = 0; r < 16; ++r) { const int sl = (r & 3) + 8 * (r >> 2); if (sl > qm) p[r] = 0.f; }
                    }
#pragma unroll
                    for (int s2 = 0; s2 < 2; ++s2) oT = mfma32(trfrag1(lds + VT + bo, st * 32 + 16 * s2, dt, tb1), pack8(p, s2), oT);
                }
            }
#pragma unroll
            for (int t = 0; t < 4; ++t)
#pragma unroll
                for (int s2 = 0; s2 < 2; ++s2) oT = mfma32(pack8(S[t], s2), qp[2 * t + s2], oT);
        }
        if (KN >= 2)
#pragma unroll
        for (int ks = 0; ks < 4; ++ks) {
            const bf16x8 vb = trfrag2(lds + VT + bo, 16 * ks, dt, tb2);
#pragma unroll
            for (int t = 0; t < 4; ++t) S[t] = mfma32(trfrag2(lds + KT, 16 * ks, t, tb2), vb, S[t]);
        }
#pragma unroll
        for (int t = 0; t < 4; ++t)
#pragma unroll
            for (int g4 = 0; g4 < 4; ++g4) { const f32x4 el = *(const LAS f32x4*)(lds + ELAST + (32 * t + 8 * g4 + 4 * hi) * 4);
#pragma unroll
                for (int e = 0; e < 4; ++e) S[t][4 * g4 + e] *= el[e]; }
        if (PASS_B && KN < 4) { asm volatile("" :: "v"(oT)); asm volatile("s_waitcnt vmcnt(0)" ::: "memory"); lds_barrier(); }
        else if (PASS_B) {
            f32x4 gnv[4], bsv[4];
#pragma unroll
            for (int g4 = 0; g4 < 4; ++g4) { gnv[g4] = *(const GAS f32x4*)(gain + dt * 32 + 8 * g4 + 4 * hi);
                bsv[g4] = (f32x4){0.f, 0.f, 0.f, 0.f}; if (KIND == 1) bsv[g4] = *(const GAS f32x4*)(bias + dt * 32 + 8 * g4 + 4 * hi); }
            float s1 = 0.f, s2 = 0.f;
#pragma unroll
            for (int r = 0; r < 16; ++r) { s1 += oT[r]; s2 += oT[r] * oT[r]; }
            s2 = xhalf_sum(s2); if (KIND == 1) s1 = xhalf_sum(s1);
            if (hi == 0) { ((LAS float*)(lds + SSQ))[(ct * 4 + dt) * 32 + q32] = s2; if (KIND == 1) ((LAS float*)(lds + SSQ2))[(ct * 4 + dt) * 32 + q32] = s1; }
            asm volatile("s_waitcnt vmcnt(0)" ::: "memory");
            lds_barrier();
            const LAS float* sq = (const LAS float*)(lds + SSQ) + ct * 128 + q32;
            const float tot2 = (sq[0] + sq[32]) + (sq[64] + sq[96]);
            float mu = 0.f, rstd;
            if (KIND == 0) rstd = rsqrtf(tot2 * (1.f / 128.f) + EPS);
            else { const LAS float* sm = (const LAS float*)(lds + SSQ2) + ct * 128 + q32; mu = ((sm[0] + sm[32]) + (sm[64] + sm[96])) * (1.f / 128.f);
                   const float var = tot2 * (1.f / 128.f) - mu * mu; rstd = rsqrtf(fmaxf(var, 0.f) + EPS); }
            GAS bf16_t* yrow = Yg + (size_t)(chk * 64 + ct * 32 + q32) * DM + dt * 32 + 4 * hi;
#pragma unroll
            for (int g4 = 0; g4 < 4; ++g4) {
                const f32x4 gn = gnv[g4], bs = bsv[g4];
                const u32x2 z = zpre[g4];
                const float v0 = ((oT[4 * g4 + 0] - mu) * rstd * gn[0] + bs[0]) * __uint_as_float(z.x << 16), v1 = ((oT[4 * g4 + 1] - mu) * rstd * gn[1] + bs[1]) * __uint_as_float(z.x & 0xffff0000u);
                const float v2 = ((oT[4 * g4 + 2] - mu) * rstd * gn[2] + bs[2]) * __uint_as_float(z.y << 16), v3 = ((oT[4 * g4 + 3] - mu) * rstd * gn[3] + bs[3]) * __uint_as_float(z.y & 0xffff0000u);
                u32x2 w; w.x = pk2(v0, v1); w.y = pk2(v2, v3); *(GAS u32x2*)(yrow + 8 * g4) = w;
            }
        } else {
            asm volatile("s_waitcnt vmcnt(0)" ::: "memory"); lds_barrier();
        }
    }
    if (!PASS_B) {
        if (ct == 0) {
#pragma unroll
            for (int t = 0; t < 4; ++t)
#pragma unroll
                for (int g4 = 0; g4 < 4; ++g4) { f32x4 u4; u4[0] = S[t][4 * g4]; u4[1] = S[t][4 * g4 + 1]; u4[2] = S[t][4 * g4 + 2]; u4[3] = S[t][4 * g4 + 3];
                    u32x2 ub; ub.x = pk2(u4[0], u4[1]); ub.y = pk2(u4[2], u4[3]); *(GAS u32x2*)((GAS bf16_t*)Ubh + (size_t)sc * 16384 + ((dt * 4 + t) * 64 + lane) * 16 + 4 * g4) = ub; }
        }
        if (KIND == 0 && wave == 0) *(GAS f32x2*)(Dbh + sc * 128 + 2 * (tid & 63)) = (f32x2){dprod0, dprod1};
    }
#undef LIN_DMA
}

template <int KIND>
__device__ __forceinline__ void passA_item(LAS unsigned char* lds, const int tid, const GAS bf16_t* Xg, const GAS bf16_t* Vg, const GAS float* aux, const float gam,
                                           GAS float* Ubh, GAS float* Dbh, const int sc) {
    constexpr int XT_ = 0, VT_ = 65536, TOT_ = RING_BYTES + 2048;
    const int lane = tid & 63, wave = __builtin_amdgcn_readfirstlane(tid >> 6), hi = lane >> 5, dt = wave & 3, th = wave >> 2;
    { u32x4 xv[8], vv[8];
#pragma unroll
      for (int i = 0; i < 8; ++i) { const int cid = tid + 512 * i, row = cid >> 4, ch = cid & 15; const size_t go = (size_t)row * DM + ch * 8; xv[i] = *(const GAS u32x4*)(Xg + go); vv[i] = *(const GAS u32x4*)(Vg + go); }
#pragma unroll
      for (int i = 0; i < 8; ++i) { const int cid = tid + 512 * i, row = cid >> 4, ch = cid & 15; *(LAS u32x4*)(lds + XT_ + off16(row, ch)) = xv[i]; *(LAS u32x4*)(lds + VT_ + off16(row, ch)) = vv[i]; } }
    __syncthreads();
    if (KIND == 0) {
        const int dkp = tid & 63, tg = wave; const f32x2 lb2 = *(const GAS f32x2*)(aux + 2 * dkp);
        float r0 = 1.f, r1 = 1.f;
#pragma unroll 4
        for (int i = 31; i >= 0; --i) { const int s_ = 32 * tg + i; LAS unsigned* p = (LAS unsigned*)(lds + XT_ + s_ * 256 + (((dkp >> 2) ^ swz(s_)) << 4) + (dkp & 3) * 4);
            const unsigned xw = *p;
            const float f0 = lb2.x + (1.f - lb2.x) * sigmoidf_(__uint_as_float(xw << 16)), f1 = lb2.y + (1.f - lb2.y) * sigmoidf_(__uint_as_float(xw & 0xffff0000u));
            *p = pk2((1.f - f0) * r0, (1.f - f1) * r1); r0 *= f0; r1 *= f1; }
        *(LAS f32x2*)(lds + TOT_ + (tg * 128 + 2 * dkp) * 4) = (f32x2){r0, r1};
    } else {
        const int dp = tid & 31, tg = tid >> 5; const float l2g = __log2f(gam);
        const GAS float* cst = aux + (size_t)(16 * tg) * 128 + dp * 4;
#pragma unroll 4
        for (int i = 0; i < 16; ++i) { const int s_ = 16 * tg + i; const f32x4 cs = *(const GAS f32x4*)(cst + (size_t)i * 128);
            const float dkf = QK_SCALE * exp2f((float)(255 - s_) * l2g);
            LAS unsigned* plo = (LAS unsigned*)(lds + XT_ + s_ * 256 + (((dp >> 2) ^ swz(s_)) << 4) + (dp & 3) * 4); LAS unsigned* phi = (LAS unsigned*)(lds + XT_ + s_ * 256 + ((((dp >> 2) + 8) ^ swz(s_)) << 4) + (dp & 3) * 4);
            const unsigned lo = *plo, hh = *phi;
            const float a0 = __uint_as_float(lo << 16), a1 = __uint_as_float(lo & 0xffff0000u), b0 = __uint_as_float(hh << 16), b1 = __uint_as_float(hh & 0xffff0000u);
            *plo = pk2((a0 * cs[0] - b0 * cs[1]) * dkf, (a1 * cs[2] - b1 * cs[3]) * dkf); *phi = pk2((b0 * cs[0] + a0 * cs[1]) * dkf, (b1 * cs[2] + a1 * cs[3]) * dkf); }
    }
    __syncthreads();
    const int x_ = (lane >> 2) & 3, gl_ = 2 * ((lane >> 4) & 1) + ((lane & 3) >> 1);
    const int tb2 = (8 * hi + x_) * 256 + (x_ << 6) + ((gl_ ^ (2 * hi)) << 4) + 8 * (lane & 1);
    f32x16 acc[2];
#pragma unroll
    for (int t2 = 0; t2 < 2; ++t2)
#pragma unroll
        for (int r = 0; r < 16; ++r) acc[t2][r] = 0.f;
#pragma unroll
    for (int ks = 0; ks < 16; ++ks) {
        if (KIND == 0 && (ks & 1) == 0 && ks > 0) {
#pragma unroll
            for (int t2 = 0; t2 < 2; ++t2)
#pragma unroll
                for (int g4 = 0; g4 < 4; ++g4) { const f32x4 tg4 = *(const LAS f32x4*)(lds + TOT_ + ((ks >> 1) * 128 + 32 * (2 * th + t2) + 8 * g4 + 4 * hi) * 4);
#pragma unroll
                    for (int e = 0; e < 4; ++e) acc[t2][4 * g4 + e] *= tg4[e]; }
        }
        const bf16x8 vb = trfrag2(lds + VT_, 16 * ks, dt, tb2);
#pragma unroll
        for (int t2 = 0; t2 < 2; ++t2) acc[t2] = mfma32(trfrag2(lds + XT_, 16 * ks, 2 * th + t2, tb2), vb, acc[t2]);
    }
#pragma unroll
    for (int t2 = 0; t2 < 2; ++t2)
#pragma unroll
        for (int g4 = 0; g4 < 4; ++g4) { f32x4 u4; u4[0] = acc[t2][4 * g4]; u4[1] = acc[t2][4 * g4 + 1]; u4[2] = acc[t2][4 * g4 + 2]; u4[3] = acc[t2][4 * g4 + 3];
            u32x2 ub; ub.x = pk2(u4[0], u4[1]); ub.y = pk2(u4[2], u4[3]); *(GAS u32x2*)((GAS bf16_t*)Ubh + (size_t)sc * 16384 + ((dt * 4 + 2 * th + t2) * 64 + lane) * 16 + 4 * g4) = ub; }
    if (KIND == 0 && tid < 128) { const LAS float* tot = (const LAS float*)(lds + TOT_) + tid; float d = 1.f;
#pragma unroll
        for (int g = 0; g < 8; ++g) d *= tot[g * 128];
        Dbh[sc * 128 + tid] = d; }
}
}


namespace rgc {
using att::f32x16; using att::mfma32;
constexpr int TB = 128, NBLK = SEQ / TB;
constexpr int CXR = 0  , XF = 33792  , PRE = 66560  , XFF = 100352  ,
              GRP = 117248  , CAR = 121344  ;
__device__ __forceinline__ void rg_chain(LAS unsigned char* lds, const int tid, const int bid, const int G, const GAS bf16_t* H0, GAS bf16_t* Y, const GAS bf16_t* WRG,
                                         const GAS float* cwg, const GAS float* cbg, const GAS float* bag, const GAS float* bxg, const GAS float* spg) {
    const int lane = tid & 63, wave = __builtin_amdgcn_readfirstlane(tid >> 6), q32 = lane & 31, hi = lane >> 5, gate = wave & 1, tt = wave >> 1;
    for (int cid = bid; cid < 256; cid += G) {
        const int xs = cid & 7, sl = cid >> 3; const int grp = (G % 8 == 0) ? xs * 8 + (sl >> 2) : (cid >> 2), jt = (G % 8 == 0) ? (sl & 3) : (cid & 3), b = grp >> 3, hb = grp & 7;
        const GAS bf16_t* cx0 = H0 + (size_t)b * SEQ * DM + hb * 128; GAS bf16_t* y0 = Y + (size_t)b * SEQ * DM + hb * 128 + jt * 32;
        bf16x8 wf[8];
        { const GAS bf16_t* wp = WRG + (size_t)gate * 128 * 1024 + hb * 128 + (size_t)(jt * 32 + q32) * 1024 + 8 * hi;
#pragma unroll
          for (int ks = 0; ks < 8; ++ks) wf[ks] = *(const GAS bf16x8*)(wp + 16 * ks); }
        const int cp = tid & 63, t8 = __builtin_amdgcn_readfirstlane(tid >> 6), chc = hb * 128 + 2 * cp;
        const f32x2 w0 = *(const GAS f32x2*)(cwg + chc), w1 = *(const GAS f32x2*)(cwg + DM + chc), w2 = *(const GAS f32x2*)(cwg + 2 * DM + chc), w3 = *(const GAS f32x2*)(cwg + 3 * DM + chc), bb = *(const GAS f32x2*)(cbg + chc);
        const int j = tid & 31, tg = tid >> 5, chj = hb * 128 + jt * 32 + j;
        const float b_a = bag[chj], b_x = bxg[chj], s_p = spg[chj];
        if (tid < 64) ((LAS float*)(lds + CAR))[tid] = 0.f;
        u32x4 pv[4], phv;
#define RGC_ISSUE(blk) do { const GAS bf16_t* cxg = cx0 + (size_t)((blk) * TB) * DM; _Pragma("unroll") for (int i = 0; i < 4; ++i) { const int cidx = tid + 512 * i; pv[i] = *(const GAS u32x4*)(cxg + (size_t)(cidx >> 4) * DM + (cidx & 15) * 8); } \
            phv = (u32x4){0u, 0u, 0u, 0u}; if (tid < 48 && (blk) != 0) phv = *(const GAS u32x4*)(cxg - (size_t)(3 - (tid >> 4)) * DM + (tid & 15) * 8); } while (0)
#define RG_S1 do { _Pragma("unroll") for (int i = 0; i < 4; ++i) { const int cidx = tid + 512 * i; *(LAS u32x4*)(lds + CXR + ((cidx >> 4) + 3) * 256 + (cidx & 15) * 16) = pv[i]; } \
            if (tid < 48) *(LAS u32x4*)(lds + CXR + (tid >> 4) * 256 + (tid & 15) * 16) = phv; } while (0)
        RGC_ISSUE(0);
        RG_S1;
        if (1 < NBLK) RGC_ISSUE(1);
#pragma unroll 1
        for (int blk = 0; blk < NBLK; ++blk) {
            lds_barrier();
            { const LAS unsigned char* rp = lds + CXR + (16 * t8) * 256 + cp * 4;
              const unsigned r0 = *(const LAS unsigned*)(rp), r1 = *(const LAS unsigned*)(rp + 256), r2 = *(const LAS unsigned*)(rp + 512);
              float xa0 = __uint_as_float(r0 << 16), xb0 = __uint_as_float(r0 & 0xffff0000u), xa1 = __uint_as_float(r1 << 16), xb1 = __uint_as_float(r1 & 0xffff0000u), xa2 = __uint_as_float(r2 << 16), xb2 = __uint_as_float(r2 & 0xffff0000u);
              const int wb = t8 * 4096 + ((cp >> 2) << 4) + (cp & 3) * 4; const bool mine = (cp >> 4) == jt;
              LAS float* xfp = (LAS float*)(lds + XFF) + ((2 * cp) & 31) * 132 + 16 * t8;
#pragma unroll
              for (int i4 = 0; i4 < 4; ++i4) { f32x4 fa, fb;
#pragma unroll
                  for (int ii = 0; ii < 4; ++ii) { const int i = 4 * i4 + ii; const unsigned r3 = *(const LAS unsigned*)(rp + (i + 3) * 256);
                      const float xa3 = __uint_as_float(r3 << 16), xb3 = __uint_as_float(r3 & 0xffff0000u);
                      const float xfa = bb.x + w0.x * xa0 + w1.x * xa1 + w2.x * xa2 + w3.x * xa3, xfb = bb.y + w0.y * xb0 + w1.y * xb1 + w2.y * xb2 + w3.y * xb3;
                      xa0 = xa1; xa1 = xa2; xa2 = xa3; xb0 = xb1; xb1 = xb2; xb2 = xb3;
                      *(LAS unsigned*)(lds + XF + ((wb ^ (lin::swz(i) << 4)) + i * 256)) = pk2(xfa, xfb);
                      fa[ii] = xfa; fb[ii] = xfb; }
                  if (mine) { *(LAS f32x4*)(xfp + 4 * i4) = fa; *(LAS f32x4*)(xfp + 132 + 4 * i4) = fb; } } }
            lds_barrier();
            { f32x16 acc;
#pragma unroll
              for (int r = 0; r < 16; ++r) acc[r] = 0.f;
              const int xb = (tt * 32 + q32) * 256 + (lin::swz(q32) << 4);
#pragma unroll
              for (int ks = 0; ks < 8; ++ks) acc = mfma32(wf[ks], *(const LAS bf16x8*)(lds + XF + (xb ^ ((2 * ks + hi) << 4))), acc);
              LAS float* pp = (LAS float*)(lds + PRE) + gate * 32 * 132 + tt * 32 + q32;
#pragma unroll
              for (int r = 0; r < 16; ++r) pp[((r & 3) + 8 * (r >> 2) + 4 * hi) * 132] = acc[r]; }
            lds_barrier();
            float av[8], uv[8]; float Ag = 1.f, Hg = 0.f;
            const size_t yo = (size_t)(blk * TB + 8 * tg) * DM + j;
            unsigned short zv[8];
#pragma unroll
            for (int i = 0; i < 8; ++i) zv[i] = y0[yo + (size_t)i * DM];
            { const LAS float* prp = (const LAS float*)(lds + PRE) + j * 132 + 8 * tg; const LAS float* pxp = (const LAS float*)(lds + XFF) + j * 132 + 8 * tg;
              const f32x4 pa0 = *(const LAS f32x4*)prp, pa1 = *(const LAS f32x4*)(prp + 4), pg0 = *(const LAS f32x4*)(prp + 32 * 132), pg1 = *(const LAS f32x4*)(prp + 32 * 132 + 4);
              const float pr[8] = {pa0[0], pa0[1], pa0[2], pa0[3], pa1[0], pa1[1], pa1[2], pa1[3]}, pg[8] = {pg0[0], pg0[1], pg0[2], pg0[3], pg1[0], pg1[1], pg1[2], pg1[3]};
              const f32x4 px0 = *(const LAS f32x4*)pxp, px1 = *(const LAS f32x4*)(pxp + 4); const float px[8] = {px0[0], px0[1], px0[2], px0[3], px1[0], px1[1], px1[2], px1[3]};
#pragma unroll
              for (int i = 0; i < 8; ++i) {
                  const float rgate = sigmoidf_(pr[i] + b_a), igate = sigmoidf_(pg[i] + b_x);
                  const float la = -8.f * rgate * s_p, e2 = 2.f * la; const float a = __expf(la);
                  const float om = (e2 > -0.01f) ? -(e2 + 0.5f * e2 * e2 + (1.f / 6.f) * e2 * e2 * e2) : 1.f - a * a;
                  const float u = __builtin_amdgcn_sqrtf(om) * igate * px[i];
                  av[i] = a; uv[i] = u; Ag *= a; Hg = a * Hg + u; } }
            *(LAS f32x2*)(lds + GRP + (tg * 32 + j) * 8) = (f32x2){Ag, Hg};
            lds_barrier();
            float h = ((const LAS float*)(lds + CAR))[(blk & 1) * 32 + j];
            {
                f32x2 ah[15];
#pragma unroll
                for (int g = 0; g < 15; ++g) ah[g] = *(const LAS f32x2*)(lds + GRP + (g * 32 + j) * 8);
#pragma unroll
                for (int g = 0; g < 15; ++g) h = (g < tg) ? ah[g].x * h + ah[g].y : h;
            }
            bf16_t yv[8];
#pragma unroll
            for (int i = 0; i < 8; ++i) { h = av[i] * h + uv[i]; yv[i] = f2bf(h * bf2f(zv[i])); }
            if (tg == 15) ((LAS float*)(lds + CAR))[((blk + 1) & 1) * 32 + j] = h;
            if (blk + 1 < NBLK) { RG_S1; if (blk + 2 < NBLK) RGC_ISSUE(blk + 2); }
#pragma unroll
            for (int i = 0; i < 8; ++i) y0[yo + (size_t)i * DM] = yv[i];
        }
#undef RG_S1
        __syncthreads();
#undef RGC_ISSUE
    }
}
}

struct Ctx { LAS unsigned char* lds; LAS u64* ptab; LAS pg8::GD* gd; int tid, lane, wave, bid, G, gw, NGW; };
__device__ __forceinline__ Ctx make_ctx(LAS unsigned char* lds_k, int wave_s) {
    Ctx c; int tid;
    asm volatile("v_mbcnt_lo_u32_b32 %0, -1, 0\n\tv_mbcnt_hi_u32_b32 %0, -1, %0\n\tv_lshl_add_u32 %0, %1, 6, %0" : "=&v"(tid) : "s"(wave_s));
    int bid = blockIdx.x, G = gridDim.x; unsigned lo_ = 0u; asm volatile("" : "+s"(bid), "+s"(G), "+s"(lo_));
    c.lds = lds_k + lo_; c.ptab = (LAS u64*)(c.lds + PTR_OFF); c.gd = (LAS pg8::GD*)(c.lds + GD_OFF);
    c.tid = tid; c.lane = tid & 63; c.wave = __builtin_amdgcn_readfirstlane(tid >> 6); c.bid = bid; c.G = G; c.gw = bid * NWAVES + c.wave; c.NGW = G * NWAVES;
    return c;
}
#define CTX_UNPACK LAS unsigned char* lds = c.lds; LAS u64* ptab = c.ptab; LAS pg8::GD* gd = c.gd; const int tid = c.tid, lane = c.lane, wave = c.wave, bid = c.bid, G = c.G, gw = c.gw, NGW = c.NGW; \
    (void)lds; (void)ptab; (void)gd; (void)tid; (void)lane; (void)wave; (void)bid; (void)G; (void)gw; (void)NGW
__device__ __forceinline__ void ph_pro(const Ctx c) {
    CTX_UNPACK;
    WSDEF;
    LAS float* scr = (LAS float*)(lds + wave * 16384);
    GAS bf16_t* WEIN = (GAS bf16_t*)(ws + WS_WEIN); GAS bf16_t* WOIN = (GAS bf16_t*)(ws + WS_WOIN);
    GAS bf16_t* WEOUT = (GAS bf16_t*)(ws + WS_WEOUT); GAS bf16_t* WOOUT = (GAS bf16_t*)(ws + WS_WOOUT);
    GAS bf16_t* WXQ = (GAS bf16_t*)(ws + WS_WXQ); GAS bf16_t* WXKV = (GAS bf16_t*)(ws + WS_WXKV); GAS bf16_t* WXO = (GAS bf16_t*)(ws + WS_WXO);
    GAS bf16_t* MN = (GAS bf16_t*)(ws + WS_MN); GAS bf16_t* XB = (GAS bf16_t*)(ws + WS_XB); GAS float* LB = (GAS float*)(ws + WS_MISC);
    const GAS float* x = INP(I_X);
    const GAS float* evw = INP(I_EVWIN); const GAS float* odw = INP(I_ODWIN);
    const GAS float* evo = INP(I_EVWOUT); const GAS float* odo = INP(I_ODWOUT);
    const GAS float* odn = INP(I_ODN); const GAS float* xan = INP(I_XAN);
    const GAS float* wq = INP(I_XAWQ); const GAS float* wkv = INP(I_XAWKV); const GAS float* wo = INP(I_XAWO);
    constexpr int NITEMS = (3 * 1536 + 9 * 512 + 4 * 256 + 2 * 512 + 2 * 64) / 2;
    for (int it = gw; it < NITEMS; it += NGW) {
        int r = it;
        if (tr_seg(r, evw, 8192, 1024, 0, 3072, WEIN, 0, nullptr, scr, lane)) continue;
        if (tr_seg(r, evw, 8192, 1024, 6144, 1024, WEIN, 3072, nullptr, scr, lane)) continue;
        if (tr_seg(r, evw, 8192, 1024, 3072, 3072, WEIN, 4096, nullptr, scr, lane)) continue;
        if (tr_seg(r, evw, 8192, 1024, 7168, 1024, WEIN, 7168, nullptr, scr, lane)) continue;
        if (tr_seg(r, odw, 6144, 1024, 0, 1024, WOIN, 0, odn, scr, lane)) continue;
        if (tr_seg(r, odw, 6144, 1024, 4096, 1024, WOIN, 1024, odn, scr, lane)) continue;
        if (tr_seg(r, odw, 6144, 1024, 1024, 3072, WOIN, 2048, odn, scr, lane)) continue;
        if (tr_seg(r, odw, 6144, 1024, 5120, 1024, WOIN, 5120, odn, scr, lane)) continue;
        if (tr_seg(r, evo, 1024, 1024, 0, 1024, WEOUT, 0, nullptr, scr, lane)) continue;
        if (tr_seg(r, evo + (size_t)1024 * 1024, 1024, 1024, 0, 1024, WEOUT + (size_t)1024 * 1024, 0, nullptr, scr, lane)) continue;
        if (tr_seg(r, odo, 1024, 1024, 0, 1024, WOOUT, 0, nullptr, scr, lane)) continue;
        if (tr_seg(r, odo + (size_t)1024 * 1024, 1024, 1024, 0, 1024, WOOUT + (size_t)1024 * 1024, 0, nullptr, scr, lane)) continue;
        if (tr_seg(r, wq, 512, 1024, 0, 512, WXQ, 0, xan, scr, lane)) continue;
        if (tr_seg(r, wq + (size_t)1024 * 512, 512, 1024, 0, 512, WXQ + (size_t)512 * 1024, 0, xan + 1024, scr, lane)) continue;
        if (tr_seg(r, wkv, 1024, 1024, 0, 1024, WXKV, 0, nullptr, scr, lane)) continue;
        if (tr_seg(r, wkv + (size_t)1024 * 1024, 1024, 1024, 0, 1024, WXKV + (size_t)1024 * 1024, 0, nullptr, scr, lane)) continue;
        if (tr_seg(r, wo, 1024, 512, 0, 1024, WXO, 0, nullptr, scr, lane)) continue;
        if (tr_seg(r, wo + (size_t)512 * 1024, 1024, 512, 0, 1024, WXO + (size_t)1024 * 512, 0, nullptr, scr, lane)) continue;
        if (tr_seg(r, INP(I_WA), 128, 1024, 0, 128, (GAS bf16_t*)(ws + WS_WRG), 0, nullptr, scr, lane)) continue;
        tr_seg(r, INP(I_WX), 128, 1024, 0, 128, (GAS bf16_t*)(ws + WS_WRG) + (size_t)128 * 1024, 0, nullptr, scr, lane);
    }
    const GAS float* evn = INP(I_EVN);
    for (int m = gw; m < MROWS; m += 2 * NGW) { rms_row2_bf16(x + (size_t)m * DM, x + (size_t)(m + NGW) * DM, evn, XB + (size_t)m * DM, XB + (size_t)(m + NGW) * DM, lane); }
    const GAS float* mem = INP(I_MEM); const GAS float* xamn = INP(I_XAMN);
    for (int m = gw; m < 2 * NB * MEML; m += NGW) { const int l = m / (NB * MEML), r = m % (NB * MEML);
        rms_row_bf16(mem + (size_t)r * DM, xamn + l * DM, MN + (size_t)m * DM, lane); }
    {
        GAS float* RT = (GAS float*)(ws + WS_XAKV); const GAS int* pos = (const GAS int*)INP(I_POS);
        for (int i = bid * NTHR + tid; i < MROWS * 16; i += G * NTHR) { const int row = i >> 4, j = i & 15; const float ang = (float)pos[row] * powf(500000.f, -(float)j / 16.f);
            *(GAS f32x2*)(RT + (size_t)i * 2) = (f32x2){cosf(ang), sinf(ang)}; }
    }
    {
        const int c = bid * NTHR + tid;
        if (c < 1024) { const GAS float* lbl = INP(I_LBL); const float l0 = lbl[c], l1 = lbl[1024 + c], l2 = lbl[2048 + c];
            const float m = fmaxf(l0, fmaxf(l1, l2)); const float e0 = expf(l0 - m), e1 = expf(l1 - m), e2 = expf(l2 - m); LB[c] = e0 / (e0 + e1 + e2);
            const float nl = -INP(I_LAM)[c]; LB[1024 + c] = (nl > 20.f) ? nl : log1pf(expf(nl)); }
    }
}
template <int ph> __device__ __forceinline__ void ph_gemm(const Ctx c) {
    CTX_UNPACK;
    int K = 1024; if (ph == PH_XO0 || ph == PH_XO1) K = 512;
    if (tid == 0) {
        WSDEF; OUTDEF; HDEF;
        GAS bf16_t* WEIN = (GAS bf16_t*)(ws + WS_WEIN); GAS bf16_t* WOIN = (GAS bf16_t*)(ws + WS_WOIN);
        GAS bf16_t* WEOUT = (GAS bf16_t*)(ws + WS_WEOUT); GAS bf16_t* WOOUT = (GAS bf16_t*)(ws + WS_WOOUT);
        GAS bf16_t* WXQ = (GAS bf16_t*)(ws + WS_WXQ); GAS bf16_t* WXKV = (GAS bf16_t*)(ws + WS_WXKV); GAS bf16_t* WXO = (GAS bf16_t*)(ws + WS_WXO);
        GAS bf16_t* XAKV = (GAS bf16_t*)(ws + WS_XAKV); GAS bf16_t* MN = (GAS bf16_t*)(ws + WS_MN); GAS bf16_t* XB = (GAS bf16_t*)(ws + WS_XB);
        GAS float* SSQ = (GAS float*)(ws + WS_CTL + CTL_SSQ);
#define d0 gd[0]
#define d1 gd[1]
        d1.nM = 1; d1.nN = 1; d1.nunits = 0; d1.diag = 0; d0.rope = nullptr; d0.kms = nullptr; d1.rope = nullptr; d1.kms = nullptr; d0.zshift = 0; d1.zshift = 0;
        GAS bf16_t* STB = (GAS bf16_t*)(ws + WS_ST);
        if (ph == PH_GEMM_A0 || ph == PH_GEMM_B0) {
            d0.A = XB; d0.Bt = WEIN + (ph == PH_GEMM_B0 ? (size_t)4096 * 1024 : 0); d0.nM = 64; d0.nN = 16; d0.kind = 0;
            d0.O = H0; d0.ldc = 1024; d0.split_cols = 1024; d0.split_stride = (long)HSTRIDE; d0.silu_t = 3; d0.ssq_r = nullptr; d0.scale = 1.f;
            if (ph == PH_GEMM_B0) { d0.rope = (const GAS float*)(ws + WS_XAKV); d0.kms = (GAS float*)(ws + WS_CTL + CTL_KMS); d0.zshift = 1;
}
        } else if (ph == PH_GEMM_C1) {
            d0.A = XB; d0.Bt = WOIN; d0.nM = 64; d0.nN = 8; d0.kind = 0;
            d0.O = H0; d0.ldc = 1024; d0.split_cols = 1024; d0.split_stride = (long)(4 * HSTRIDE); d0.silu_t = 1; d0.ssq_r = SSQ + 1 * MROWS; d0.scale = 1.f;

        } else if (ph == PH_GEMM_D1) {
            d0.A = XB; d0.Bt = WOIN + (size_t)2048 * 1024; d0.nM = 64; d0.nN = 16; d0.kind = 0;
            d0.O = H0; d0.ldc = 1024; d0.split_cols = 1024; d0.split_stride = (long)HSTRIDE; d0.silu_t = 3; d0.ssq_r = SSQ + 1 * MROWS; d0.scale = 1.f;
            d1.A = XB; d1.Bt = WOIN; d1.nM = 64; d1.nN = 8; d1.kind = 0; d1.diag = 0; d1.nunits = 512;
            d1.O = (GAS bf16_t*)out; d1.ldc = 1024; d1.split_cols = 1024; d1.split_stride = (long)HSTRIDE; d1.silu_t = 1; d1.ssq_r = SSQ + 1 * MROWS; d1.scale = 1.f;
        } else if (ph == PH_OUT_B0 || ph == PH_OUT_C1) {
            d0.nM = 64; d0.nN = 4; d0.kind = -1; d0.zshift = -1;
            d1.nM = 64; d1.nN = 4; d1.kind = 2; d1.out = out; d1.xb = XB; d1.ssq_w = SSQ + ((ph == PH_OUT_B0) ? 0 : 2) * MROWS;
            if (ph == PH_OUT_B0) { d0.A = Y; d0.Bt = WEOUT; d1.A = STB; d1.Bt = WEOUT + (size_t)1024 * 1024; d1.base = INP(I_X); }
            else { d0.A = (GAS bf16_t*)out + HSTRIDE; d0.Bt = WOOUT; d1.A = Y; d1.Bt = WOOUT + (size_t)1024 * 1024; d1.base = (const GAS float*)XB; }
        } else if (ph == PH_XQ0 || ph == PH_XQ1) {
            const int l = (ph == PH_XQ1);
            d0.A = XB; d0.Bt = WXQ + (size_t)l * 512 * 1024; d0.nM = 64; d0.nN = 2; d0.kind = 0;
            d0.O = H0; d0.ldc = 512; d0.split_cols = 0; d0.silu_t = -1; d0.ssq_r = SSQ + (l ? 2 : 0) * MROWS; d0.scale = QK_SCALE * LOG2E;
            if (l == 0) {
                d1.A = MN; d1.Bt = WXKV; d1.nM = 16; d1.nN = 8; d1.kind = 0; d1.diag = 1;
                d1.O = XAKV; d1.ldc = 1024; d1.split_cols = 1024; d1.split_stride = 0; d1.silu_t = -1; d1.ssq_r = nullptr; d1.scale = 1.f;
                d1.nunits = 64;
            }
        } else {
            const int l = (ph == PH_XO1);
            d0.A = H1; d0.Bt = WXO + (size_t)l * 1024 * 512; d0.nM = 64; d0.nN = 4; d0.kind = l ? ((G == 256) ? 4 : 1) : 2;
            d0.base = (const GAS float*)XB; d0.out = out; d0.xb = XB; d0.ssq_w = SSQ + (l ? 3 : 1) * MROWS;
            if (l) { d0.ssq_r = INP(I_FIN); d0.kms = (GAS float*)(ws + WS_CTL + 8192); }
        }
        d0.nunits = d0.nM * d0.nN;
#undef d0
#undef d1
    }
    __syncthreads();
    if (ph == PH_GEMM_A0 || ph == PH_GEMM_B0 || ph == PH_GEMM_D1 || ph == PH_GEMM_C1) {
        const int grp_ = (bid >> 3) & 3;
        for (int i_ = 0; i_ < grp_; ++i_) { __builtin_amdgcn_s_sleep(36); }
    }
    pg8::Sched S; S.G = G; S.c = bid;
    pg8::gemm_phase<true, true, ph == PH_XO1, (ph == PH_XO0 || ph == PH_OUT_C1 || ph == PH_XO1), (ph == PH_XO1)>(lds, K, S, gd, tid);
}
template <bool PASS_B, bool DRY = false, int KN = 4> __device__ __forceinline__ void ph_hgrn(const Ctx c) {
    CTX_UNPACK;
    WSDEF; HDEF; const GAS float* LB = (const GAS float*)(ws + WS_MISC); GAS float* UST = (GAS float*)(ws + WS_ST); GAS float* DST = (GAS float*)(ws + WS_MISC + 64 * 1024);
    const GAS float* gain = INP(I_EVGAIN);
    for (int item = bid; item < 512; item += G) {
        const int bh = item >> 3, sc = (PASS_B && item >= 256) ? 7 - (item & 7) : (item & 7), b = bh >> 3, hh = bh & 7;
        if (!PASS_B && sc == 7) continue;
        const size_t ro = ((size_t)b * SEQ + sc * 256) * DM + hh * HD;
        if (!PASS_B) lin::passA_item<0>(lds, tid, H1 + ro, H2 + ro, LB + hh * HD, 0.f, (GAS float*)((GAS bf16_t*)UST + (size_t)bh * 8 * 16384), DST + bh * 8 * 128, sc);
        else lin::linatt_item<0, PASS_B, KN>(lds, tid, H0 + ro, H1 + ro, H2 + ro, LB + hh * HD, 0.f, 0.f, (GAS float*)((GAS bf16_t*)UST + (size_t)bh * 8 * 16384), DST + bh * 8 * 128, sc, (DRY ? (GAS bf16_t*)lds_ptr(ptab + 26) : Y) + ro, Y + ro, gain + hh * HD, nullptr);
        __syncthreads();
    }
}
template <bool DRY, int KN = 4> __device__ __forceinline__ void ph_moba(const Ctx c) {
    CTX_UNPACK;
    WSDEF; HDEF; const GAS float* KMEAN = (const GAS float*)(ws + WS_CTL + CTL_KMS); GAS bf16_t* OUTB = (GAS bf16_t*)(ws + WS_ST); (void)DRY;
    for (int u = bid; u < 256; u += G) {
        const int xs = u & 7, sl = u >> 3; const int bh = (G % 8 == 0) ? xs * 8 + (sl >> 2) : (u >> 2), pr = (G % 8 == 0) ? (sl & 3) : (u & 3), b = bh >> 3, hh = bh & 7;
#pragma unroll 1
        for (int half = 0; half < 2; ++half) {
            const int qb = half ? pr : 7 - pr;
            const size_t row0 = (size_t)b * SEQ + qb * 256, bo = (size_t)b * SEQ * DM + hh * HD;
            att::attn_unit<1, KN>(lds, tid, H0 + row0 * DM + hh * HD, DM, QK_SCALE * LOG2E, H1 + bo, H2 + bo, DM, qb, KMEAN + (size_t)b * 8 * DM + hh * HD,
                              OUTB + row0 * DM + hh * HD, DM, OUTB + row0 * DM + hh * HD);
        }
    }
}
template <int ph> __device__ __forceinline__ void ph_xatt(const Ctx c) {
    CTX_UNPACK;
    const int l = (ph == PH_XATT1);
    WSDEF; HDEF;
    if (ph == PH_XATT0) {
        GAS float* TAB = (GAS float*)(ws + WS_MN); const GAS int* pos = (const GAS int*)INP(I_POS);
        for (int i = bid * NTHR + tid; i < MROWS * 64; i += G * NTHR) {
            const int row = i >> 6, j = i & 63; const float ang = (float)pos[row] * powf(10000.f, -(float)j / 64.f);
            *(GAS f32x2*)(TAB + (size_t)i * 2) = (f32x2){cosf(ang), sinf(ang)};
        }
    } const GAS bf16_t* KV = (const GAS bf16_t*)(ws + WS_XAKV) + (size_t)l * 2048 * 1024;
    for (int u = bid; u < 256; u += G) {
        const int b = u >> 5, hh = (u >> 3) & 3, qt = u & 7;
        const size_t row0 = (size_t)b * SEQ + qt * 256;
        att::attn_unit<0>(lds, tid, H0 + row0 * 512 + hh * HD, 512, 1.f, KV + (size_t)b * 256 * 1024 + hh * HD, KV + (size_t)b * 256 * 1024 + 512 + hh * HD, 1024, 0, nullptr,
                          H1 + row0 * 512 + hh * HD, 512, nullptr);
    }
}
__device__ __forceinline__ void ph_rglru(const Ctx c) {
    CTX_UNPACK;
    WSDEF; HDEF;
    OUTDEF;
    rgc::rg_chain(lds, tid, bid, G, (const GAS bf16_t*)out, (GAS bf16_t*)out + HSTRIDE, (const GAS bf16_t*)(ws + WS_WRG), INP(I_CW), INP(I_CB), INP(I_BA), INP(I_BX), (const GAS float*)(ws + WS_MISC + 4096));
}
template <bool PASS_B, bool DRY = false> __device__ __forceinline__ void ph_ret(const Ctx c) {
    CTX_UNPACK;
    WSDEF; HDEF; GAS float* UST = (GAS float*)(ws + WS_ST); const GAS float* TAB = (const GAS float*)(ws + WS_MN);
    const GAS float* gain = INP(I_RGAIN); const GAS float* bias = INP(I_RBIAS);
    for (int item = bid; item < 512; item += G) {
        const int bh = item >> 3, sc = (PASS_B && item >= 256) ? 7 - (item & 7) : (item & 7), b = bh >> 3, hh = bh & 7;
        if (!PASS_B && sc == 7) continue;
        const size_t row0 = (size_t)b * SEQ + sc * 256, ro = row0 * DM + hh * HD;
        const float gam = 1.f - exp2f(-5.f - (float)hh);
        if (!PASS_B) lin::passA_item<1>(lds, tid, H1 + ro, H2 + ro, TAB + row0 * 128, gam, (GAS float*)((GAS bf16_t*)UST + (size_t)bh * 8 * 16384), nullptr, sc);
        else lin::linatt_item<1, PASS_B>(lds, tid, H0 + ro, H1 + ro, H2 + ro, TAB + row0 * 128, gam, exp2f(256.f * __log2f(gam)), (GAS float*)((GAS bf16_t*)UST + (size_t)bh * 8 * 16384), nullptr, sc, (DRY ? (GAS bf16_t*)(ws + WS_XB) : Y) + ro, Y + ro, gain + hh * HD, bias + hh * HD);
        __syncthreads();
    }
}
__device__ __forceinline__ void ph_fin(const Ctx c) {
    CTX_UNPACK;
    OUTDEF; const GAS float* fin = INP(I_FIN);
    for (int m = gw; m < MROWS; m += NGW) {
        GAS f32x4* xr = (GAS f32x4*)(out + (size_t)m * DM) + lane; const GAS f32x4* gr = (const GAS f32x4*)fin + lane;
        f32x4 v[4]; float s = 0.f;
#pragma unroll
        for (int j = 0; j < 4; ++j) { v[j] = xr[64 * j]; s += (v[j].x * v[j].x + v[j].y * v[j].y) + (v[j].z * v[j].z + v[j].w * v[j].w); }
        const float r = rsqrtf(wave_sum(s) * (1.f / DM) + EPS);
#pragma unroll
        for (int j = 0; j < 4; ++j) { const f32x4 g = gr[64 * j]; xr[64 * j] = (f32x4){v[j].x * r * g.x, v[j].y * r * g.y, v[j].z * r * g.z, v[j].w * r * g.w}; }
    }
}

#define IN(k) (ph_lo <= (k) && (k) < ph_hi)
#define SEAM(k) do { if (IN(k) && IN((k) + 1)) xcd_barrier(bar); } while (0)
__global__ void __launch_bounds__(NTHR, 2) mega_fwd(Args args) {
    extern __shared__ __attribute__((aligned(16))) unsigned char lds_raw[];
    LAS unsigned char* lds_k = (LAS unsigned char*)lds_raw;
    const int tid_k = threadIdx.x;
    for (int u = tid_k; u < (LDS_BYTES - RING_BYTES) / 4; u += NTHR) ((LAS unsigned*)(lds_k + RING_BYTES))[u] = 0u;
    __syncthreads();
    if (tid_k == 0) {
        LAS u64* ptab = (LAS u64*)(lds_k + PTR_OFF);
#pragma unroll
        for (int i = 0; i < 26; ++i) ptab[i] = (u64)args.in[i];
        ptab[26] = (u64)args.out; ptab[27] = (u64)args.ws;
    }
    __syncthreads();
    XcdBarrier bar;
    { LAS u64* ptab = (LAS u64*)(lds_k + PTR_OFF); WSDEF; bar = xcd_barrier_post((GAS unsigned*)(ws + WS_CTL) + CW_BAR, (volatile LAS unsigned*)(lds_k + MISC_OFF) + 8); bar.wave = __builtin_amdgcn_readfirstlane(tid_k >> 6); }
    const int ph_lo = args.ph_lo, ph_hi = args.ph_hi;
    const int wave_s = __builtin_amdgcn_readfirstlane(tid_k >> 6);

    if (IN(PH_PRO)) ph_pro(make_ctx(lds_k, wave_s));
    SEAM(PH_PRO);
    if (IN(PH_GEMM_A0)) ph_gemm<PH_GEMM_A0>(make_ctx(lds_k, wave_s));
    SEAM(PH_GEMM_A0);
    if (IN(PH_HGRN_A)) ph_hgrn<false>(make_ctx(lds_k, wave_s));
    SEAM(PH_HGRN_A);
    if (IN(PH_HGRN)) ph_hgrn<true>(make_ctx(lds_k, wave_s));
    SEAM(PH_HGRN);
    if (IN(PH_GEMM_B0)) ph_gemm<PH_GEMM_B0>(make_ctx(lds_k, wave_s));
    SEAM(PH_GEMM_B0);
    if (IN(PH_MOBA)) ph_moba<false>(make_ctx(lds_k, wave_s));
    SEAM(PH_MOBA);
    if (IN(PH_OUT_B0)) ph_gemm<PH_OUT_B0>(make_ctx(lds_k, wave_s));
    SEAM(PH_OUT_B0);
    if (IN(PH_XQ0)) ph_gemm<PH_XQ0>(make_ctx(lds_k, wave_s));
    SEAM(PH_XQ0);
    if (IN(PH_XATT0)) ph_xatt<PH_XATT0>(make_ctx(lds_k, wave_s));
    SEAM(PH_XATT0);
    if (IN(PH_XO0)) ph_gemm<PH_XO0>(make_ctx(lds_k, wave_s));
    SEAM(PH_XO0);
    if (IN(PH_GEMM_D1)) ph_gemm<PH_GEMM_D1>(make_ctx(lds_k, wave_s));
    SEAM(PH_GEMM_D1);
    if (IN(PH_RET_A)) ph_ret<false>(make_ctx(lds_k, wave_s));
    SEAM(PH_RET_A);
    if (IN(PH_RET)) ph_ret<true>(make_ctx(lds_k, wave_s));
    if (IN(PH_RET) && IN(PH_RGLRU)) __syncthreads();
    if (IN(PH_RGLRU)) ph_rglru(make_ctx(lds_k, wave_s));
    SEAM(PH_RGLRU);
    if (IN(PH_OUT_C1)) ph_gemm<PH_OUT_C1>(make_ctx(lds_k, wave_s));
    SEAM(PH_OUT_C1);
    if (IN(PH_XQ1)) ph_gemm<PH_XQ1>(make_ctx(lds_k, wave_s));
    SEAM(PH_XQ1);
    if (IN(PH_XATT1)) ph_xatt<PH_XATT1>(make_ctx(lds_k, wave_s));
    SEAM(PH_XATT1);
    if (IN(PH_XO1)) ph_gemm<PH_XO1>(make_ctx(lds_k, wave_s));
    if (gridDim.x != 256) {
        SEAM(PH_XO1);
        if (IN(PH_FIN)) ph_fin(make_ctx(lds_k, wave_s));
    }
}

extern "C" void kernel_launch(void* const* d_in, const int* in_sizes, int n_in, void* d_out, int out_size, void* d_ws, size_t ws_size, hipStream_t stream) {
    static int grid = 0;
    if (grid == 0) {
        if (n_in != 26 || out_size != MROWS * DM || ws_size < WS_END) { fprintf(stderr, "kernel_launch: unexpected shapes (n_in %d out %d ws %zu)\n", n_in, out_size, ws_size); grid = -1; return; }
        int dev = 0, cus = 0, per_cu = 0;
        hipGetDevice(&dev); hipDeviceGetAttribute(&cus, hipDeviceAttributeMultiprocessorCount, dev);
        hipFuncSetAttribute((const void*)mega_fwd, hipFuncAttributeMaxDynamicSharedMemorySize, LDS_BYTES);
        hipOccupancyMaxActiveBlocksPerMultiprocessor(&per_cu, (const void*)mega_fwd, NTHR, LDS_BYTES);
        if (per_cu < 1) { fprintf(stderr, "kernel_launch: occupancy query says %d blocks/CU\n", per_cu); per_cu = 1; }
        (void)hipGetLastError();
        grid = cus;
    }
    if (grid < 0) return;
    hipMemsetAsync((char*)d_ws + WS_CTL, 0, CTL_ZERO_BYTES, stream);
    Args a{};
    for (int i = 0; i < 26; ++i) a.in[i] = d_in[i];
    a.out = (float*)d_out; a.ws = (unsigned char*)d_ws;
#ifndef MK_PER_PHASE
    a.ph_lo = 0; a.ph_hi = PH_COUNT;
    void* kargs[] = {&a};
    hipError_t e = hipLaunchCooperativeKernel((const void*)mega_fwd, dim3(grid), dim3(NTHR), kargs, LDS_BYTES, stream);
    if (e != hipSuccess) fprintf(stderr, "cooperative launch failed: %s (grid %d)\n", hipGetErrorString(e), grid);
#else
    for (int p = 0; p < PH_COUNT; ++p) { a.ph_lo = p; a.ph_hi = p + 1; hipLaunchKernelGGL(mega_fwd, dim3(grid), dim3(NTHR), LDS_BYTES, stream, a); }
#endif
}
```

Measured before the change: 1.234 ms.

## Apply many micro-optimizations across GEMM, barriers, transpose, scans and tables

Several unrelated changes land together. The XQ1 GEMM gets a half-width N tile variant with its own pipeline schedule, and the grid barrier now spins on a single top-level generation counter instead of per-XCD counters. Weight-transpose loads are software-pipelined across items, and RMS-norm gain loads are hoisted ahead of the reduction. The softmax exponentials and HGRN gate computations are packed into float2 vectors, pass-A loops are compacted to skip the idle items, and the rope table uses sincosf with a hoisted per-thread frequency. The barrier change could add contention on one shared counter, and the half-N tile doubles the number of work units.

New measurement: 1.199 ms. 2.8% less time.

```diff
diff --git a/kernel.hip b/kernel.hip
--- a/kernel.hip
+++ b/kernel.hip
@@ -102,7 +102,7 @@
     }
 };
 
-template <bool BASE16  , bool WOUT  >
+template <bool BASE16  , bool WOUT  , bool HALFN = false  >
 __device__ __forceinline__ void epilogue(const f32x4 (&acc)[2][2][4][2], const LAS GD* dl, const Unit& u, int wr, int wc, int fr, int fq) {
     GD d;
     d.kind = (int)uni32((unsigned)dl->kind);
@@ -111,7 +111,7 @@
     else { d.base = (const GAS float*)uni64((u64)dl->base); d.out = (GAS float*)uni64((u64)dl->out); d.xb = (GAS bf16_t*)uni64((u64)dl->xb); d.ssq_w = (GAS float*)uni64((u64)dl->ssq_w); }
     const int row0 = u.pm * BM + wr * 64 + fr;
     if (d.kind == 0) {
-        int colt = u.pn * BM; GAS bf16_t* base = d.O; bool act = false; int tsp = -1;
+        int colt = u.pn * (HALFN ? HALF : BM); GAS bf16_t* base = d.O; bool act = false; int tsp = -1;
         if (d.split_cols) { const int t = colt / d.split_cols; base += (size_t)t * d.split_stride; colt -= t * d.split_cols; act = (t == d.silu_t); tsp = t; if (act) base += (size_t)d.zshift * d.split_stride; }
         const int col0 = colt + wc * 32 + 8 * fq;
         const bool do_rope = (d.rope != nullptr) && (tsp == 0 || tsp == 1) && (wc == 0);
@@ -150,7 +150,7 @@
 _Pragma("unroll") \
                         for (int q4 = 0; q4 < 4; ++q4) tcn[q4] = tp[q4]; } } \
 _Pragma("unroll") \
-                for (int bj = 0; bj < 2; ++bj) { \
+                for (int bj = 0; bj < (HALFN ? 1 : 2); ++bj) { \
                     f32x4 v0 = acc[ai][bj][m][0] * rs, v1 = acc[ai][bj][m][1] * rs; \
                     if (act) { \
 _Pragma("unroll") \
@@ -294,7 +294,7 @@
     }
 }
 
-template <bool ALIGN_EPI, bool SP2, bool FUSE_FIN = false, bool BASE16 = false, bool WOUT = true>
+template <bool ALIGN_EPI, bool SP2, bool FUSE_FIN = false, bool BASE16 = false, bool WOUT = true, bool HALFN = false  >
 __device__ __forceinline__ void gemm_phase(LAS unsigned char* lds, const int K, const Sched& S, const LAS GD* gd, const int tid) {
     const int wid = __builtin_amdgcn_readfirstlane(tid >> 6), lane = tid & 63, wr = wid >> 2, wc = wid & 3, fr = lane & 15, fq = lane >> 4;
     const int nt = K / BK;
@@ -320,7 +320,7 @@
 #define PG8_BAR __builtin_amdgcn_s_barrier()
 #define PG8_SCHED __builtin_amdgcn_sched_barrier(0)
 #define PG8_UA(u) ((const char*)uni64((u64)gd[(u).g].A) + (size_t)(u).pm * tstep)
-#define PG8_UB(u) ((const char*)uni64((u64)gd[(u).g].Bt) + (size_t)(u).pn * tstep)
+#define PG8_UB(u) ((const char*)uni64((u64)gd[(u).g].Bt) + (size_t)(u).pn * (HALFN ? hstep : tstep))
     Unit cur, nxt; int ui = 0; bool fin_pend = false;
     if (!S.next(0, cur, gd)) return;
     f32x4 acc[2][2][4][2];
@@ -334,6 +334,13 @@
                 for (int n = 0; n < 2; ++n) acc[a][b][m][n] = (f32x4){0.f, 0.f, 0.f, 0.f};
     bf16x8 At[4][2], B0[2][2], B1[2][2];
     const char* cA = PG8_UA(cur); const char* cB = PG8_UB(cur);
+    if constexpr (SP2 && HALFN) {
+        PG8_STAGE(PG8_SB(0, 0), cB, voffB); PG8_STAGE(PG8_SA(0, 0), cA, voffA); PG8_STAGE(PG8_SA(0, 1), cA + hstep, voffA);
+        if (wr == 1) PG8_BAR;
+        PG8_WAIT_V(2); PG8_BAR;
+        PG8_STAGE(PG8_SB(1, 0), cB + kstep, voffB); PG8_STAGE(PG8_SA(1, 0), cA + kstep, voffA);
+        PG8_WAIT_V(4); PG8_BAR;
+    } else
     if constexpr (SP2) {
         PG8_STAGE(PG8_SB(0, 0), cB, voffB); PG8_STAGE(PG8_SB(0, 1), cB + hstep, voffB); PG8_STAGE(PG8_SA(0, 0), cA, voffA); PG8_STAGE(PG8_SA(0, 1), cA + hstep, voffA);
         if (wr == 1) PG8_BAR;
@@ -355,6 +362,16 @@
             const char* a1 = cA + (size_t)(t + 1) * kstep;
             const char* a2 = last ? nA : cA + (size_t)(t + 2) * kstep; const char* b2 = last ? nB : cB + (size_t)(t + 2) * kstep;
             const char* a3 = a2 + kstep; const char* b3 = b2 + kstep;
+            if constexpr (SP2 && HALFN) {
+            PG8_LDB(B0, 0, 0); PG8_SCHED; PG8_LDA(At, 0, 0); PG8_STAGE(PG8_SA(1, 1), a1 + hstep, voffA);
+            PG8_WAIT_V(6); PG8_WAIT_L(0); PG8_BAR; PG8_MMA(0, 0, At, B0); PG8_BAR; PG8_SCHED;
+            PG8_LDA(At, 0, 1); PG8_STAGE(PG8_SB(0, 0), b2, voffB); PG8_STAGE(PG8_SA(0, 0), a2, voffA);
+            PG8_WAIT_V(6); PG8_WAIT_L(0); PG8_BAR; PG8_MMA(1, 0, At, B0); PG8_BAR; PG8_SCHED;
+            PG8_LDB(B0, 1, 0); PG8_SCHED; PG8_LDA(At, 1, 0); PG8_STAGE(PG8_SA(0, 1), a2 + hstep, voffA);
+            PG8_WAIT_V(6); PG8_WAIT_L(0); PG8_BAR; PG8_MMA(0, 0, At, B0); PG8_BAR; PG8_SCHED;
+            PG8_LDA(At, 1, 1); PG8_STAGE(PG8_SB(1, 0), b3, voffB); PG8_STAGE(PG8_SA(1, 0), a3, voffA);
+            PG8_WAIT_V(6); PG8_WAIT_L(0); PG8_BAR; PG8_MMA(1, 0, At, B0); PG8_BAR; PG8_SCHED;
+            } else
             if constexpr (SP2) {
             PG8_LDB(B0, 0, 0); PG8_LDB(B1, 0, 1); PG8_SCHED; PG8_LDA(At, 0, 0); PG8_STAGE(PG8_SA(1, 1), a1 + hstep, voffA);
             PG8_WAIT_V(8); PG8_WAIT_L(0); PG8_BAR; PG8_MMA(0, 0, At, B0); PG8_MMA(0, 1, At, B1); PG8_BAR; PG8_SCHED;
@@ -388,7 +405,7 @@
             if constexpr (ALIGN_EPI) { if (wr == 0) PG8_BAR; }
             if (FUSE_FIN && (int)uni32((unsigned)gd[cur.g].kind) == 4) fin_pend = true;
             else {
-                epilogue<BASE16, WOUT>(acc, gd + cur.g, cur, wr, wc, fr, fq);
+                epilogue<BASE16, WOUT, HALFN>(acc, gd + cur.g, cur, wr, wc, fr, fq);
 #pragma unroll
                 for (int a = 0; a < 2; ++a)
 #pragma unroll
@@ -473,10 +490,9 @@
             if (og + 1u == (tg + 1u) * nx) xb_add(&bar[XB_TOPGEN], 1u);
             else XB_SPIN(xb_ld(&bar[XB_TOPGEN]) == tg, bar);
             __builtin_amdgcn_fence(__ATOMIC_ACQUIRE, "agent");
-            xb_add(&bar[XB_XGEN(b.x)], 1u);
             asm volatile("s_waitcnt vmcnt(0)" ::: "memory");
         } else {
-            XB_SPIN(xb_ld(&bar[XB_XGEN(b.x)]) == gen, bar);
+            XB_SPIN(xb_ld(&bar[XB_TOPGEN]) == gen, bar);
             __builtin_amdgcn_fence(__ATOMIC_ACQUIRE, "agent");
             asm volatile("s_waitcnt vmcnt(0)" ::: "memory");
         }
@@ -488,27 +504,33 @@
 enum { I_X = 0, I_MEM, I_POS, I_LBL, I_EVN, I_EVWIN, I_EVGAIN, I_EVWOUT, I_ODN, I_ODWIN, I_CW, I_CB, I_WA, I_BA, I_WX, I_BX, I_LAM, I_RGAIN, I_RBIAS, I_ODWOUT,
        I_XAN, I_XAMN, I_XAWQ, I_XAWKV, I_XAWO, I_FIN };
 
-__device__ __forceinline__ void tr_item(const GAS float* W, int ldw, int k0, int nsrc, GAS bf16_t* WT, int ldt, int ndst, int kdst, const GAS float* gain, LAS float* scr, int lane) {
+struct TrD { const GAS float* W; GAS bf16_t* WT; const GAS float* gain; int ldw, k0, nsrc, ldt, ndst, kdst; };
+__device__ __forceinline__ void tr_load(const TrD& d, f32x4 (&v)[16], float (&g)[16], int lane) {
     const int n4 = lane & 15, kq = lane >> 4;
-    f32x4 v[16];
-#pragma unroll
-    for (int i = 0; i < 16; ++i) v[i] = *(const GAS f32x4*)(W + (size_t)(k0 + kq + 4 * i) * ldw + nsrc + 4 * n4);
-#pragma unroll
-    for (int i = 0; i < 16; ++i) { const int kk = kq + 4 * i; f32x4 x = v[i]; if (gain) x = x * gain[k0 + kk];
+#pragma unroll
+    for (int i = 0; i < 16; ++i) v[i] = *(const GAS f32x4*)(d.W + (size_t)(d.k0 + kq + 4 * i) * d.ldw + d.nsrc + 4 * n4);
+    const GAS float* gp = d.gain ? d.gain + d.k0 : d.W;
+#pragma unroll
+    for (int i = 0; i < 16; ++i) g[i] = gp[kq + 4 * i];
+}
+__device__ __forceinline__ void tr_store(const TrD& d, const f32x4 (&v)[16], const float (&g)[16], LAS float* scr, int lane) {
+    const int n4 = lane & 15, kq = lane >> 4; const bool hg = d.gain != nullptr;
+#pragma unroll
+    for (int i = 0; i < 16; ++i) { const int kk = kq + 4 * i; const float gg = hg ? g[i] : 1.f; const f32x4 x = v[i] * gg;
         *(LAS f32x4*)(scr + kk * 64 + ((4 * n4 + 8 * (kk >> 3)) & 63)) = x; }
     LDS_WAIT(); asm volatile("" ::: "memory");
     const int c = lane & 7;
 #pragma unroll
-    for (int j = 0; j < 8; ++j) { const int n = (lane >> 3) + 8 * j; const LAS float* s = scr + (8 * c) * 64 + ((n + 8 * c) & 63);
-        u32x4 o; o.x = pk2(s[0 * 64], s[1 * 64]); o.y = pk2(s[2 * 64], s[3 * 64]); o.z = pk2(s[4 * 64], s[5 * 64]); o.w = pk2(s[6 * 64], s[7 * 64]);
-        *(GAS u32x4*)(WT + (size_t)(ndst + n) * ldt + kdst + 8 * c) = o; }
+    for (int j = 0; j < 8; ++j) { const int n = (lane >> 3) + 8 * j; const LAS float* sp = scr + (8 * c) * 64 + ((n + 8 * c) & 63);
+        u32x4 o; o.x = pk2(sp[0 * 64], sp[1 * 64]); o.y = pk2(sp[2 * 64], sp[3 * 64]); o.z = pk2(sp[4 * 64], sp[5 * 64]); o.w = pk2(sp[6 * 64], sp[7 * 64]);
+        *(GAS u32x4*)(d.WT + (size_t)(d.ndst + n) * d.ldt + d.kdst + 8 * c) = o; }
     LDS_WAIT(); asm volatile("" ::: "memory");
 }
-__device__ __forceinline__ bool tr_seg(int& r, const GAS float* W, int ldw, int K, int nsrc0, int ncols, GAS bf16_t* WT, int ndst0, const GAS float* gain, LAS float* scr, int lane) {
+__device__ __forceinline__ bool tr_seg(int& r, const GAS float* W, int ldw, int K, int nsrc0, int ncols, GAS bf16_t* WT, int ndst0, const GAS float* gain, TrD& d) {
     const int nblk = ncols / 64, items = (K / 64) * nblk;
     if (r >= items) { r -= items; return false; }
     const int kb = r / nblk, nb = r % nblk;
-    tr_item(W, ldw, 64 * kb, nsrc0 + 64 * nb, WT, K, ndst0 + 64 * nb, 64 * kb, gain, scr, lane);
+    d.W = W; d.ldw = ldw; d.k0 = 64 * kb; d.nsrc = nsrc0 + 64 * nb; d.WT = WT; d.ldt = K; d.ndst = ndst0 + 64 * nb; d.kdst = 64 * kb; d.gain = gain;
     return true;
 }
 __device__ __forceinline__ void rms_row_bf16(const GAS float* xrow, const GAS float* gain, GAS bf16_t* orow, int lane) {
@@ -516,10 +538,13 @@
     f32x4 v[4]; float s = 0.f;
 #pragma unroll
     for (int j = 0; j < 4; ++j) { v[j] = xr[64 * j]; s += (v[j].x * v[j].x + v[j].y * v[j].y) + (v[j].z * v[j].z + v[j].w * v[j].w); }
+    f32x4 gv[4];
+#pragma unroll
+    for (int j = 0; j < 4; ++j) gv[j] = gr[64 * j];
     const float r = rsqrtf(wave_sum(s) * (1.f / DM) + EPS);
     GAS u32x2* o8 = (GAS u32x2*)orow + lane;
 #pragma unroll
-    for (int j = 0; j < 4; ++j) { const f32x4 g = gr[64 * j]; u32x2 w; w.x = pk2(v[j].x * r * g.x, v[j].y * r * g.y); w.y = pk2(v[j].z * r * g.z, v[j].w * r * g.w); o8[64 * j] = w; }
+    for (int j = 0; j < 4; ++j) { const f32x4 g = gv[j]; u32x2 w; w.x = pk2(v[j].x * r * g.x, v[j].y * r * g.y); w.y = pk2(v[j].z * r * g.z, v[j].w * r * g.w); o8[64 * j] = w; }
 }
 
 __device__ __forceinline__ void rms_row2_bf16(const GAS float* xa, const GAS float* xb, const GAS float* gain, GAS bf16_t* oa, GAS bf16_t* ob, int lane) {
@@ -529,10 +554,13 @@
     for (int j = 0; j < 4; ++j) { va[j] = pa[64 * j]; vb[j] = pb[64 * j]; }
 #pragma unroll
     for (int j = 0; j < 4; ++j) { sa += (va[j].x * va[j].x + va[j].y * va[j].y) + (va[j].z * va[j].z + va[j].w * va[j].w); sb += (vb[j].x * vb[j].x + vb[j].y * vb[j].y) + (vb[j].z * vb[j].z + vb[j].w * vb[j].w); }
+    f32x4 gv[4];
+#pragma unroll
+    for (int j = 0; j < 4; ++j) gv[j] = gr[64 * j];
     const float ra = rsqrtf(wave_sum(sa) * (1.f / DM) + EPS), rb = rsqrtf(wave_sum(sb) * (1.f / DM) + EPS);
     GAS u32x2* o8a = (GAS u32x2*)oa + lane; GAS u32x2* o8b = (GAS u32x2*)ob + lane;
 #pragma unroll
-    for (int j = 0; j < 4; ++j) { const f32x4 g = gr[64 * j]; u32x2 w; w.x = pk2(va[j].x * ra * g.x, va[j].y * ra * g.y); w.y = pk2(va[j].z * ra * g.z, va[j].w * ra * g.w); o8a[64 * j] = w;
+    for (int j = 0; j < 4; ++j) { const f32x4 g = gv[j]; u32x2 w; w.x = pk2(va[j].x * ra * g.x, va[j].y * ra * g.y); w.y = pk2(va[j].z * ra * g.z, va[j].w * ra * g.w); o8a[64 * j] = w;
         w.x = pk2(vb[j].x * rb * g.x, vb[j].y * rb * g.y); w.y = pk2(vb[j].z * rb * g.z, vb[j].w * rb * g.w); o8b[64 * j] = w; }
 }
 enum { PH_PRO = 0, PH_GEMM_A0, PH_HGRN_A, PH_HGRN, PH_GEMM_B0, PH_MOBA, PH_OUT_B0, PH_XQ0, PH_XATT0, PH_XO0,
@@ -663,8 +691,14 @@
             }
             float ls = 0.f;
             const float nm = moff - m_run;
-#pragma unroll
-            for (int r = 0; r < 16; ++r) { p0[r] = __builtin_amdgcn_exp2f(fmaf(p0[r], sc, nm)); p1[r] = __builtin_amdgcn_exp2f(fmaf(p1[r], sc, nm)); ls += p0[r] + p1[r]; }
+            {
+                const f32x2 sc2 = (f32x2){sc, sc}, nm2 = (f32x2){nm, nm}; f32x2 ls2 = (f32x2){0.f, 0.f};
+#pragma unroll
+                for (int r = 0; r < 16; r += 2) {
+                    const f32x2 t0 = (f32x2){p0[r], p0[r + 1]} * sc2 + nm2, t1 = (f32x2){p1[r], p1[r + 1]} * sc2 + nm2;
+                    const f32x2 e0 = (f32x2){__builtin_amdgcn_exp2f(t0.x), __builtin_amdgcn_exp2f(t0.y)}, e1 = (f32x2){__builtin_amdgcn_exp2f(t1.x), __builtin_amdgcn_exp2f(t1.y)};
+                    p0[r] = e0.x; p0[r + 1] = e0.y; p1[r] = e1.x; p1[r + 1] = e1.y; ls2 += e0 + e1; }
+                ls = ls2.x + ls2.y; }
             l_run += ls;
             if (KN >= 4) {
             bf16x8 pa[2][2];
@@ -791,30 +825,35 @@
         const int bo = (chk & 1) * 16384;
         if (KIND == 0) {
             const int dkp = tid_c & 63, tg = __builtin_amdgcn_readfirstlane(tid_c >> 6);
-            float pl0[8], pl1[8], kk0[8], kk1[8]; float p0 = 1.f, p1 = 1.f;
+            f32x2 pl[8], kk[8]; f32x2 pp_ = (f32x2){1.f, 1.f};
+            const f32x2 one2_ = (f32x2){1.f, 1.f}, oml_ = one2_ - lb2, nl2_ = (f32x2){-LOG2E, -LOG2E};
             const LAS unsigned char* xrp = lds + XR + bo + tg * 2048 + dkp * 4;
 #pragma unroll
             for (int i = 0; i < 8; ++i) { const unsigned xw = *(const LAS unsigned*)(xrp + i * 256);
-                const float f0 = lb2.x + (1.f - lb2.x) * sigmoidf_(__uint_as_float(xw << 16)), f1 = lb2.y + (1.f - lb2.y) * sigmoidf_(__uint_as_float(xw & 0xffff0000u));
-                p0 *= f0; p1 *= f1; pl0[i] = p0; pl1[i] = p1; kk0[i] = 1.f - f0; kk1[i] = 1.f - f1; }
-            *(LAS f32x2*)(lds + TOT + (tg * 128 + 2 * dkp) * 4) = (f32x2){p0, p1};
+                const f32x2 t_ = (f32x2){__uint_as_float(xw << 16), __uint_as_float(xw & 0xffff0000u)} * nl2_;
+                const f32x2 d_ = (f32x2){__builtin_amdgcn_exp2f(t_.x), __builtin_amdgcn_exp2f(t_.y)} + one2_;
+                const f32x2 f_ = lb2 + oml_ * (f32x2){__builtin_amdgcn_rcpf(d_.x), __builtin_amdgcn_rcpf(d_.y)};
+                pp_ = pp_ * f_; pl[i] = pp_; kk[i] = one2_ - f_; }
+            *(LAS f32x2*)(lds + TOT + (tg * 128 + 2 * dkp) * 4) = pp_;
             lds_barrier();
             f32x2 T[8];
 #pragma unroll
             for (int g = 0; g < 8; ++g) T[g] = *(const LAS f32x2*)(lds + TOT + (g * 128 + 2 * dkp) * 4);
-            float R0 = 1.f, R1 = 1.f;
-#pragma unroll
-            for (int g = 0; g < 8; ++g) { const bool in = (tg < 4) ? (g >= tg && g < 4) : (g >= 4 && g < tg); if (in) { R0 *= T[g].x; R1 *= T[g].y; } }
-            if (tg < 4) { R0 = __builtin_amdgcn_rcpf(R0); R1 = __builtin_amdgcn_rcpf(R1); }
+            f32x2 R_ = one2_;
+#pragma unroll
+            for (int g = 0; g < 8; ++g) { const bool in = (tg < 4) ? (g >= tg && g < 4) : (g >= 4 && g < tg); if (in) R_ = R_ * T[g]; }
+            if (tg < 4) R_ = (f32x2){__builtin_amdgcn_rcpf(R_.x), __builtin_amdgcn_rcpf(R_.y)};
             const int wb = tg * 2048 + ((dkp >> 2) << 4) + (dkp & 3) * 4;
             const LAS unsigned char* qrp = lds + QR + bo + tg * 2048 + dkp * 4;
 #pragma unroll
-            for (int i = 0; i < 8; ++i) { const float E0 = pl0[i] * R0, E1 = pl1[i] * R1;
+            for (int i = 0; i < 8; ++i) { const f32x2 E_ = pl[i] * R_;
                 const int o = (wb ^ (swz(8 * tg + i) << 4)) + i * 256;
-                *(LAS unsigned*)(lds + KT + o) = pk2(kk0[i] * __builtin_amdgcn_rcpf(E0), kk1[i] * __builtin_amdgcn_rcpf(E1));
-                if (PASS_B) { const unsigned qw = *(const LAS unsigned*)(qrp + i * 256); *(LAS unsigned*)(lds + QT + o) = pk2(__uint_as_float(qw << 16) * E0, __uint_as_float(qw & 0xffff0000u) * E1); } }
-            if (tg == 0) { const float er0 = (T[0].x * T[1].x) * (T[2].x * T[3].x), er1 = (T[0].y * T[1].y) * (T[2].y * T[3].y), el0 = (T[4].x * T[5].x) * (T[6].x * T[7].x), el1 = (T[4].y * T[5].y) * (T[6].y * T[7].y);
-                *(LAS f32x2*)(lds + EREF + dkp * 8) = (f32x2){er0, er1}; *(LAS f32x2*)(lds + ELAST + dkp * 8) = (f32x2){el0, el1}; dprod0 *= er0 * el0; dprod1 *= er1 * el1; }
+                const f32x2 kt_ = kk[i] * (f32x2){__builtin_amdgcn_rcpf(E_.x), __builtin_amdgcn_rcpf(E_.y)};
+                *(LAS unsigned*)(lds + KT + o) = pk2(kt_.x, kt_.y);
+                if (PASS_B) { const unsigned qw = *(const LAS unsigned*)(qrp + i * 256); const f32x2 qe_ = (f32x2){__uint_as_float(qw << 16), __uint_as_float(qw & 0xffff0000u)} * E_;
+                    *(LAS unsigned*)(lds + QT + o) = pk2(qe_.x, qe_.y); } }
+            if (tg == 0) { const f32x2 er_ = (T[0] * T[1]) * (T[2] * T[3]), el_ = (T[4] * T[5]) * (T[6] * T[7]);
+                *(LAS f32x2*)(lds + EREF + dkp * 8) = er_; *(LAS f32x2*)(lds + ELAST + dkp * 8) = el_; dprod0 *= er_.x * el_.x; dprod1 *= er_.y * el_.y; }
         } else {
             const int dp = tid_c & 31, tg = tid_c >> 5;
             const GAS float* cst = aux + (size_t)(chk * 64 + 4 * tg) * 128 + dp * 4;
@@ -951,20 +990,26 @@
     if (KIND == 0) {
         const int dkp = tid & 63, tg = wave; const f32x2 lb2 = *(const GAS f32x2*)(aux + 2 * dkp);
         float r0 = 1.f, r1 = 1.f;
-#pragma unroll 4
+        unsigned xws[32];
+#pragma unroll
+        for (int i = 0; i < 32; ++i) { const int s_ = 32 * tg + i; xws[i] = *(const LAS unsigned*)(lds + XT_ + s_ * 256 + (((dkp >> 2) ^ swz(s_)) << 4) + (dkp & 3) * 4); }
+#pragma unroll
         for (int i = 31; i >= 0; --i) { const int s_ = 32 * tg + i; LAS unsigned* p = (LAS unsigned*)(lds + XT_ + s_ * 256 + (((dkp >> 2) ^ swz(s_)) << 4) + (dkp & 3) * 4);
-            const unsigned xw = *p;
+            const unsigned xw = xws[i];
             const float f0 = lb2.x + (1.f - lb2.x) * sigmoidf_(__uint_as_float(xw << 16)), f1 = lb2.y + (1.f - lb2.y) * sigmoidf_(__uint_as_float(xw & 0xffff0000u));
             *p = pk2((1.f - f0) * r0, (1.f - f1) * r1); r0 *= f0; r1 *= f1; }
         *(LAS f32x2*)(lds + TOT_ + (tg * 128 + 2 * dkp) * 4) = (f32x2){r0, r1};
     } else {
         const int dp = tid & 31, tg = tid >> 5; const float l2g = __log2f(gam);
         const GAS float* cst = aux + (size_t)(16 * tg) * 128 + dp * 4;
-#pragma unroll 4
+        unsigned los[16], his[16];
+#pragma unroll
+        for (int i = 0; i < 16; ++i) { const int s_ = 16 * tg + i; los[i] = *(const LAS unsigned*)(lds + XT_ + s_ * 256 + (((dp >> 2) ^ swz(s_)) << 4) + (dp & 3) * 4); his[i] = *(const LAS unsigned*)(lds + XT_ + s_ * 256 + ((((dp >> 2) + 8) ^ swz(s_)) << 4) + (dp & 3) * 4); }
+#pragma unroll
         for (int i = 0; i < 16; ++i) { const int s_ = 16 * tg + i; const f32x4 cs = *(const GAS f32x4*)(cst + (size_t)i * 128);
             const float dkf = QK_SCALE * exp2f((float)(255 - s_) * l2g);
             LAS unsigned* plo = (LAS unsigned*)(lds + XT_ + s_ * 256 + (((dp >> 2) ^ swz(s_)) << 4) + (dp & 3) * 4); LAS unsigned* phi = (LAS unsigned*)(lds + XT_ + s_ * 256 + ((((dp >> 2) + 8) ^ swz(s_)) << 4) + (dp & 3) * 4);
-            const unsigned lo = *plo, hh = *phi;
+            const unsigned lo = los[i], hh = his[i];
             const float a0 = __uint_as_float(lo << 16), a1 = __uint_as_float(lo & 0xffff0000u), b0 = __uint_as_float(hh << 16), b1 = __uint_as_float(hh & 0xffff0000u);
             *plo = pk2((a0 * cs[0] - b0 * cs[1]) * dkf, (a1 * cs[2] - b1 * cs[3]) * dkf); *phi = pk2((b0 * cs[0] + a0 * cs[1]) * dkf, (b1 * cs[2] + a1 * cs[3]) * dkf); }
     }
@@ -1035,20 +1080,23 @@
         for (int blk = 0; blk < NBLK; ++blk) {
             lds_barrier();
             { const LAS unsigned char* rp = lds + CXR + (16 * t8) * 256 + cp * 4;
-              const unsigned r0 = *(const LAS unsigned*)(rp), r1 = *(const LAS unsigned*)(rp + 256), r2 = *(const LAS unsigned*)(rp + 512);
-              float xa0 = __uint_as_float(r0 << 16), xb0 = __uint_as_float(r0 & 0xffff0000u), xa1 = __uint_as_float(r1 << 16), xb1 = __uint_as_float(r1 & 0xffff0000u), xa2 = __uint_as_float(r2 << 16), xb2 = __uint_as_float(r2 & 0xffff0000u);
+              unsigned rr[19];
+#pragma unroll
+              for (int i = 0; i < 19; ++i) rr[i] = *(const LAS unsigned*)(rp + i * 256);
+#define RGC_UNP2(r_) ((f32x2){__uint_as_float((r_) << 16), __uint_as_float((r_) & 0xffff0000u)})
+              f32x2 x0 = RGC_UNP2(rr[0]), x1 = RGC_UNP2(rr[1]), x2 = RGC_UNP2(rr[2]);
               const int wb = t8 * 4096 + ((cp >> 2) << 4) + (cp & 3) * 4; const bool mine = (cp >> 4) == jt;
               LAS float* xfp = (LAS float*)(lds + XFF) + ((2 * cp) & 31) * 132 + 16 * t8;
 #pragma unroll
               for (int i4 = 0; i4 < 4; ++i4) { f32x4 fa, fb;
 #pragma unroll
-                  for (int ii = 0; ii < 4; ++ii) { const int i = 4 * i4 + ii; const unsigned r3 = *(const LAS unsigned*)(rp + (i + 3) * 256);
-                      const float xa3 = __uint_as_float(r3 << 16), xb3 = __uint_as_float(r3 & 0xffff0000u);
-                      const float xfa = bb.x + w0.x * xa0 + w1.x * xa1 + w2.x * xa2 + w3.x * xa3, xfb = bb.y + w0.y * xb0 + w1.y * xb1 + w2.y * xb2 + w3.y * xb3;
-                      xa0 = xa1; xa1 = xa2; xa2 = xa3; xb0 = xb1; xb1 = xb2; xb2 = xb3;
-                      *(LAS unsigned*)(lds + XF + ((wb ^ (lin::swz(i) << 4)) + i * 256)) = pk2(xfa, xfb);
-                      fa[ii] = xfa; fb[ii] = xfb; }
+                  for (int ii = 0; ii < 4; ++ii) { const int i = 4 * i4 + ii; const f32x2 x3 = RGC_UNP2(rr[i + 3]);
+                      const f32x2 xf = bb + w0 * x0 + w1 * x1 + w2 * x2 + w3 * x3;
+                      x0 = x1; x1 = x2; x2 = x3;
+                      *(LAS unsigned*)(lds + XF + ((wb ^ (lin::swz(i) << 4)) + i * 256)) = pk2(xf.x, xf.y);
+                      fa[ii] = xf.x; fb[ii] = xf.y; }
                   if (mine) { *(LAS f32x4*)(xfp + 4 * i4) = fa; *(LAS f32x4*)(xfp + 132 + 4 * i4) = fb; } } }
+#undef RGC_UNP2
             lds_barrier();
             { f32x16 acc;
 #pragma unroll
@@ -1062,20 +1110,29 @@
             lds_barrier();
             float av[8], uv[8]; float Ag = 1.f, Hg = 0.f;
             const size_t yo = (size_t)(blk * TB + 8 * tg) * DM + j;
-            unsigned short zv[8];
-#pragma unroll
-            for (int i = 0; i < 8; ++i) zv[i] = y0[yo + (size_t)i * DM];
+            const int jodd = j & 1;
+            const size_t yo2 = (size_t)(blk * TB + 8 * tg + 4 * jodd) * DM + (j & ~1);
+            unsigned zw[4];
+#pragma unroll
+            for (int i = 0; i < 4; ++i) zw[i] = *(const GAS unsigned*)(y0 + yo2 + (size_t)i * DM);
             { const LAS float* prp = (const LAS float*)(lds + PRE) + j * 132 + 8 * tg; const LAS float* pxp = (const LAS float*)(lds + XFF) + j * 132 + 8 * tg;
               const f32x4 pa0 = *(const LAS f32x4*)prp, pa1 = *(const LAS f32x4*)(prp + 4), pg0 = *(const LAS f32x4*)(prp + 32 * 132), pg1 = *(const LAS f32x4*)(prp + 32 * 132 + 4);
               const float pr[8] = {pa0[0], pa0[1], pa0[2], pa0[3], pa1[0], pa1[1], pa1[2], pa1[3]}, pg[8] = {pg0[0], pg0[1], pg0[2], pg0[3], pg1[0], pg1[1], pg1[2], pg1[3]};
               const f32x4 px0 = *(const LAS f32x4*)pxp, px1 = *(const LAS f32x4*)(pxp + 4); const float px[8] = {px0[0], px0[1], px0[2], px0[3], px1[0], px1[1], px1[2], px1[3]};
-#pragma unroll
-              for (int i = 0; i < 8; ++i) {
-                  const float rgate = sigmoidf_(pr[i] + b_a), igate = sigmoidf_(pg[i] + b_x);
-                  const float la = -8.f * rgate * s_p, e2 = 2.f * la; const float a = __expf(la);
-                  const float om = (e2 > -0.01f) ? -(e2 + 0.5f * e2 * e2 + (1.f / 6.f) * e2 * e2 * e2) : 1.f - a * a;
-                  const float u = __builtin_amdgcn_sqrtf(om) * igate * px[i];
-                  av[i] = a; uv[i] = u; Ag *= a; Hg = a * Hg + u; } }
+              const float NL2E = -1.4426950408889634f; const f32x2 nl2 = (f32x2){NL2E, NL2E}, one2 = (f32x2){1.f, 1.f};
+              const f32x2 ca2 = (f32x2){b_a * NL2E, b_a * NL2E}, cx2 = (f32x2){b_x * NL2E, b_x * NL2E}, sp8 = (f32x2){-8.f * s_p, -8.f * s_p};
+#pragma unroll
+              for (int i = 0; i < 8; i += 2) {
+                  const f32x2 ta = (f32x2){pr[i], pr[i + 1]} * nl2 + ca2, tx = (f32x2){pg[i], pg[i + 1]} * nl2 + cx2;
+                  const f32x2 da = (f32x2){__builtin_amdgcn_exp2f(ta.x), __builtin_amdgcn_exp2f(ta.y)} + one2, dx = (f32x2){__builtin_amdgcn_exp2f(tx.x), __builtin_amdgcn_exp2f(tx.y)} + one2;
+                  const f32x2 rgate = (f32x2){__builtin_amdgcn_rcpf(da.x), __builtin_amdgcn_rcpf(da.y)}, igate = (f32x2){__builtin_amdgcn_rcpf(dx.x), __builtin_amdgcn_rcpf(dx.y)};
+                  const f32x2 la = rgate * sp8, e2 = la + la, lt = la * (f32x2){1.4426950408889634f, 1.4426950408889634f};
+                  const f32x2 a = (f32x2){__builtin_amdgcn_exp2f(lt.x), __builtin_amdgcn_exp2f(lt.y)};
+                  const f32x2 omB = one2 - a * a, omA = -(e2 + (f32x2){0.5f, 0.5f} * e2 * e2 + (f32x2){1.f / 6.f, 1.f / 6.f} * e2 * e2 * e2);
+                  const f32x2 om = (f32x2){(e2.x > -0.01f) ? omA.x : omB.x, (e2.y > -0.01f) ? omA.y : omB.y};
+                  const f32x2 u = (f32x2){__builtin_amdgcn_sqrtf(om.x), __builtin_amdgcn_sqrtf(om.y)} * igate * (f32x2){px[i], px[i + 1]};
+                  av[i] = a.x; av[i + 1] = a.y; uv[i] = u.x; uv[i + 1] = u.y;
+                  Ag *= a.x; Hg = a.x * Hg + u.x; Ag *= a.y; Hg = a.y * Hg + u.y; } }
             *(LAS f32x2*)(lds + GRP + (tg * 32 + j) * 8) = (f32x2){Ag, Hg};
             lds_barrier();
             float h = ((const LAS float*)(lds + CAR))[(blk & 1) * 32 + j];
@@ -1086,13 +1143,24 @@
 #pragma unroll
                 for (int g = 0; g < 15; ++g) h = (g < tg) ? ah[g].x * h + ah[g].y : h;
             }
-            bf16_t yv[8];
-#pragma unroll
-            for (int i = 0; i < 8; ++i) { h = av[i] * h + uv[i]; yv[i] = f2bf(h * bf2f(zv[i])); }
+            float yl[4], yh[4];
+#pragma unroll
+            for (int i = 0; i < 4; ++i) { const unsigned pw = (unsigned)__builtin_amdgcn_update_dpp(0, (int)zw[i], 0xB1, 0xF, 0xF, false);
+                const unsigned own = jodd ? (zw[i] & 0xffff0000u) : (zw[i] << 16), oth = jodd ? (pw & 0xffff0000u) : (pw << 16);
+                yl[i] = __uint_as_float(jodd ? oth : own); yh[i] = __uint_as_float(jodd ? own : oth); }
+#pragma unroll
+            for (int i = 0; i < 4; ++i) { h = av[i] * h + uv[i]; yl[i] *= h; }
+#pragma unroll
+            for (int i = 0; i < 4; ++i) { h = av[4 + i] * h + uv[4 + i]; yh[i] *= h; }
+            unsigned yw[4];
+#pragma unroll
+            for (int i = 0; i < 4; ++i) { const float keep = jodd ? yh[i] : yl[i], send = jodd ? yl[i] : yh[i];
+                const float recv = __int_as_float(__builtin_amdgcn_update_dpp(0, __float_as_int(send), 0xB1, 0xF, 0xF, false));
+                yw[i] = jodd ? pk2(recv, keep) : pk2(keep, recv); }
             if (tg == 15) ((LAS float*)(lds + CAR))[((blk + 1) & 1) * 32 + j] = h;
             if (blk + 1 < NBLK) { RG_S1; if (blk + 2 < NBLK) RGC_ISSUE(blk + 2); }
 #pragma unroll
-            for (int i = 0; i < 8; ++i) y0[yo + (size_t)i * DM] = yv[i];
+            for (int i = 0; i < 4; ++i) *(GAS unsigned*)(y0 + yo2 + (size_t)i * DM) = yw[i];
         }
 #undef RG_S1
         __syncthreads();
@@ -1126,28 +1194,42 @@
     const GAS float* odn = INP(I_ODN); const GAS float* xan = INP(I_XAN);
     const GAS float* wq = INP(I_XAWQ); const GAS float* wkv = INP(I_XAWKV); const GAS float* wo = INP(I_XAWO);
     constexpr int NITEMS = (3 * 1536 + 9 * 512 + 4 * 256 + 2 * 512 + 2 * 64) / 2;
-    for (int it = gw; it < NITEMS; it += NGW) {
-        int r = it;
-        if (tr_seg(r, evw, 8192, 1024, 0, 3072, WEIN, 0, nullptr, scr, lane)) continue;
-        if (tr_seg(r, evw, 8192, 1024, 6144, 1024, WEIN, 3072, nullptr, scr, lane)) continue;
-        if (tr_seg(r, evw, 8192, 1024, 3072, 3072, WEIN, 4096, nullptr, scr, lane)) continue;
-        if (tr_seg(r, evw, 8192, 1024, 7168, 1024, WEIN, 7168, nullptr, scr, lane)) continue;
-        if (tr_seg(r, odw, 6144, 1024, 0, 1024, WOIN, 0, odn, scr, lane)) continue;
-        if (tr_seg(r, odw, 6144, 1024, 4096, 1024, WOIN, 1024, odn, scr, lane)) continue;
-        if (tr_seg(r, odw, 6144, 1024, 1024, 3072, WOIN, 2048, odn, scr, lane)) continue;
-        if (tr_seg(r, odw, 6144, 1024, 5120, 1024, WOIN, 5120, odn, scr, lane)) continue;
-        if (tr_seg(r, evo, 1024, 1024, 0, 1024, WEOUT, 0, nullptr, scr, lane)) continue;
-        if (tr_seg(r, evo + (size_t)1024 * 1024, 1024, 1024, 0, 1024, WEOUT + (size_t)1024 * 1024, 0, nullptr, scr, lane)) continue;
-        if (tr_seg(r, odo, 1024, 1024, 0, 1024, WOOUT, 0, nullptr, scr, lane)) continue;
-        if (tr_seg(r, odo + (size_t)1024 * 1024, 1024, 1024, 0, 1024, WOOUT + (size_t)1024 * 1024, 0, nullptr, scr, lane)) continue;
-        if (tr_seg(r, wq, 512, 1024, 0, 512, WXQ, 0, xan, scr, lane)) continue;
-        if (tr_seg(r, wq + (size_t)1024 * 512, 512, 1024, 0, 512, WXQ + (size_t)512 * 1024, 0, xan + 1024, scr, lane)) continue;
-        if (tr_seg(r, wkv, 1024, 1024, 0, 1024, WXKV, 0, nullptr, scr, lane)) continue;
-        if (tr_seg(r, wkv + (size_t)1024 * 1024, 1024, 1024, 0, 1024, WXKV + (size_t)1024 * 1024, 0, nullptr, scr, lane)) continue;
-        if (tr_seg(r, wo, 1024, 512, 0, 1024, WXO, 0, nullptr, scr, lane)) continue;
-        if (tr_seg(r, wo + (size_t)512 * 1024, 1024, 512, 0, 1024, WXO + (size_t)1024 * 512, 0, nullptr, scr, lane)) continue;
-        if (tr_seg(r, INP(I_WA), 128, 1024, 0, 128, (GAS bf16_t*)(ws + WS_WRG), 0, nullptr, scr, lane)) continue;
-        tr_seg(r, INP(I_WX), 128, 1024, 0, 128, (GAS bf16_t*)(ws + WS_WRG) + (size_t)128 * 1024, 0, nullptr, scr, lane);
+    auto tr_find = [&](int it_, TrD& d_) {
+        int r = it_;
+        if (tr_seg(r, evw, 8192, 1024, 0, 3072, WEIN, 0, nullptr, d_)) return;
+        if (tr_seg(r, evw, 8192, 1024, 6144, 1024, WEIN, 3072, nullptr, d_)) return;
+        if (tr_seg(r, evw, 8192, 1024, 3072, 3072, WEIN, 4096, nullptr, d_)) return;
+        if (tr_seg(r, evw, 8192, 1024, 7168, 1024, WEIN, 7168, nullptr, d_)) return;
+        if (tr_seg(r, odw, 6144, 1024, 0, 1024, WOIN, 0, odn, d_)) return;
+        if (tr_seg(r, odw, 6144, 1024, 4096, 1024, WOIN, 1024, odn, d_)) return;
+        if (tr_seg(r, odw, 6144, 1024, 1024, 3072, WOIN, 2048, odn, d_)) return;
+        if (tr_seg(r, odw, 6144, 1024, 5120, 1024, WOIN, 5120, odn, d_)) return;
+        if (tr_seg(r, evo, 1024, 1024, 0, 1024, WEOUT, 0, nullptr, d_)) return;
+        if (tr_seg(r, evo + (size_t)1024 * 1024, 1024, 1024, 0, 1024, WEOUT + (size_t)1024 * 1024, 0, nullptr, d_)) return;
+        if (tr_seg(r, odo, 1024, 1024, 0, 1024, WOOUT, 0, nullptr, d_)) return;
+        if (tr_seg(r, odo + (size_t)1024 * 1024, 1024, 1024, 0, 1024, WOOUT + (size_t)1024 * 1024, 0, nullptr, d_)) return;
+        if (tr_seg(r, wq, 512, 1024, 0, 512, WXQ, 0, xan, d_)) return;
+        if (tr_seg(r, wq + (size_t)1024 * 512, 512, 1024, 0, 512, WXQ + (size_t)512 * 1024, 0, xan + 1024, d_)) return;
+        if (tr_seg(r, wkv, 1024, 1024, 0, 1024, WXKV, 0, nullptr, d_)) return;
+        if (tr_seg(r, wkv + (size_t)1024 * 1024, 1024, 1024, 0, 1024, WXKV + (size_t)1024 * 1024, 0, nullptr, d_)) return;
+        if (tr_seg(r, wo, 1024, 512, 0, 1024, WXO, 0, nullptr, d_)) return;
+        if (tr_seg(r, wo + (size_t)512 * 1024, 1024, 512, 0, 1024, WXO + (size_t)1024 * 512, 0, nullptr, d_)) return;
+        if (tr_seg(r, INP(I_WA), 128, 1024, 0, 128, (GAS bf16_t*)(ws + WS_WRG), 0, nullptr, d_)) return;
+        tr_seg(r, INP(I_WX), 128, 1024, 0, 128, (GAS bf16_t*)(ws + WS_WRG) + (size_t)128 * 1024, 0, nullptr, d_);
+    };
+    {
+        int it = gw; bool have = it < NITEMS;
+        TrD cur{}, nx{}; f32x4 va[16], vb[16]; float ga[16], gb[16];
+        if (have) { tr_find(it, cur); tr_load(cur, va, ga, lane); }
+        while (have) {
+            const int itn = it + NGW; const bool hn = itn < NITEMS;
+            if (hn) { tr_find(itn, nx); tr_load(nx, vb, gb, lane); }
+            tr_store(cur, va, ga, scr, lane);
+            if (hn) { cur = nx;
+#pragma unroll
+                for (int i = 0; i < 16; ++i) { va[i] = vb[i]; ga[i] = gb[i]; } }
+            have = hn; it = itn;
+        }
     }
     const GAS float* evn = INP(I_EVN);
     for (int m = gw; m < MROWS; m += 2 * NGW) { rms_row2_bf16(x + (size_t)m * DM, x + (size_t)(m + NGW) * DM, evn, XB + (size_t)m * DM, XB + (size_t)(m + NGW) * DM, lane); }
@@ -1201,7 +1283,7 @@
             else { d0.A = (GAS bf16_t*)out + HSTRIDE; d0.Bt = WOOUT; d1.A = Y; d1.Bt = WOOUT + (size_t)1024 * 1024; d1.base = (const GAS float*)XB; }
         } else if (ph == PH_XQ0 || ph == PH_XQ1) {
             const int l = (ph == PH_XQ1);
-            d0.A = XB; d0.Bt = WXQ + (size_t)l * 512 * 1024; d0.nM = 64; d0.nN = 2; d0.kind = 0;
+            d0.A = XB; d0.Bt = WXQ + (size_t)l * 512 * 1024; d0.nM = 64; d0.nN = l ? 4 : 2; d0.kind = 0;
             d0.O = H0; d0.ldc = 512; d0.split_cols = 0; d0.silu_t = -1; d0.ssq_r = SSQ + (l ? 2 : 0) * MROWS; d0.scale = QK_SCALE * LOG2E;
             if (l == 0) {
                 d1.A = MN; d1.Bt = WXKV; d1.nM = 16; d1.nN = 8; d1.kind = 0; d1.diag = 1;
@@ -1224,15 +1306,14 @@
         for (int i_ = 0; i_ < grp_; ++i_) { __builtin_amdgcn_s_sleep(36); }
     }
     pg8::Sched S; S.G = G; S.c = bid;
-    pg8::gemm_phase<true, true, ph == PH_XO1, (ph == PH_XO0 || ph == PH_OUT_C1 || ph == PH_XO1), (ph == PH_XO1)>(lds, K, S, gd, tid);
+    pg8::gemm_phase<true, true, ph == PH_XO1, (ph == PH_XO0 || ph == PH_OUT_C1 || ph == PH_XO1), (ph == PH_XO1), (ph == PH_XQ1)>(lds, K, S, gd, tid);
 }
 template <bool PASS_B, bool DRY = false, int KN = 4> __device__ __forceinline__ void ph_hgrn(const Ctx c) {
     CTX_UNPACK;
     WSDEF; HDEF; const GAS float* LB = (const GAS float*)(ws + WS_MISC); GAS float* UST = (GAS float*)(ws + WS_ST); GAS float* DST = (GAS float*)(ws + WS_MISC + 64 * 1024);
     const GAS float* gain = INP(I_EVGAIN);
-    for (int item = bid; item < 512; item += G) {
-        const int bh = item >> 3, sc = (PASS_B && item >= 256) ? 7 - (item & 7) : (item & 7), b = bh >> 3, hh = bh & 7;
-        if (!PASS_B && sc == 7) continue;
+    for (int item = bid; item < (PASS_B ? 512 : 448); item += G) {
+        const int bh = PASS_B ? (item >> 3) : (item / 7), sc = PASS_B ? ((item >= 256) ? 7 - (item & 7) : (item & 7)) : (item % 7), b = bh >> 3, hh = bh & 7;
         const size_t ro = ((size_t)b * SEQ + sc * 256) * DM + hh * HD;
         if (!PASS_B) lin::passA_item<0>(lds, tid, H1 + ro, H2 + ro, LB + hh * HD, 0.f, (GAS float*)((GAS bf16_t*)UST + (size_t)bh * 8 * 16384), DST + bh * 8 * 128, sc);
         else lin::linatt_item<0, PASS_B, KN>(lds, tid, H0 + ro, H1 + ro, H2 + ro, LB + hh * HD, 0.f, 0.f, (GAS float*)((GAS bf16_t*)UST + (size_t)bh * 8 * 16384), DST + bh * 8 * 128, sc, (DRY ? (GAS bf16_t*)lds_ptr(ptab + 26) : Y) + ro, Y + ro, gain + hh * HD, nullptr);
@@ -1259,9 +1340,10 @@
     WSDEF; HDEF;
     if (ph == PH_XATT0) {
         GAS float* TAB = (GAS float*)(ws + WS_MN); const GAS int* pos = (const GAS int*)INP(I_POS);
+        const float fr_ = powf(10000.f, -(float)(tid & 63) / 64.f);
         for (int i = bid * NTHR + tid; i < MROWS * 64; i += G * NTHR) {
-            const int row = i >> 6, j = i & 63; const float ang = (float)pos[row] * powf(10000.f, -(float)j / 64.f);
-            *(GAS f32x2*)(TAB + (size_t)i * 2) = (f32x2){cosf(ang), sinf(ang)};
+            float sn_, cs_; sincosf((float)pos[i >> 6] * fr_, &sn_, &cs_);
+            *(GAS f32x2*)(TAB + (size_t)i * 2) = (f32x2){cs_, sn_};
         }
     } const GAS bf16_t* KV = (const GAS bf16_t*)(ws + WS_XAKV) + (size_t)l * 2048 * 1024;
     for (int u = bid; u < 256; u += G) {
@@ -1281,9 +1363,8 @@
     CTX_UNPACK;
     WSDEF; HDEF; GAS float* UST = (GAS float*)(ws + WS_ST); const GAS float* TAB = (const GAS float*)(ws + WS_MN);
     const GAS float* gain = INP(I_RGAIN); const GAS float* bias = INP(I_RBIAS);
-    for (int item = bid; item < 512; item += G) {
-        const int bh = item >> 3, sc = (PASS_B && item >= 256) ? 7 - (item & 7) : (item & 7), b = bh >> 3, hh = bh & 7;
-        if (!PASS_B && sc == 7) continue;
+    for (int item = bid; item < (PASS_B ? 512 : 448); item += G) {
+        const int bh = PASS_B ? (item >> 3) : (item / 7), sc = PASS_B ? ((item >= 256) ? 7 - (item & 7) : (item & 7)) : (item % 7), b = bh >> 3, hh = bh & 7;
         const size_t row0 = (size_t)b * SEQ + sc * 256, ro = row0 * DM + hh * HD;
         const float gam = 1.f - exp2f(-5.f - (float)hh);
         if (!PASS_B) lin::passA_item<1>(lds, tid, H1 + ro, H2 + ro, TAB + row0 * 128, gam, (GAS float*)((GAS bf16_t*)UST + (size_t)bh * 8 * 16384), nullptr, sc);
```
